# Kernel optimization log

Hardware: AMD Instinct MI355X
Metric: run time of the kernel (lower is better)

The kernel has to match this reference:

```python
"""Hybrid decoder trunk with parallel head groups (Hymba-style integration).

Each layer: RMSNorm -> one combined input projection whose columns are split among
three causal token mixers (S5 diagonal state space, chunked gMLP spatial gating,
multi-scale trailing mean pooling), each widened with a SiLU gate path of its own width
-> concatenation over head groups -> one output projection -> residual add.
A final RMSNorm follows the last layer.

Inputs : x (BATCH, SEQ, D_MODEL) float32 plus per-layer parameters stacked on a leading DEPTH axis.
Output : (BATCH, SEQ, D_MODEL)
"""
import math
import jax, jax.numpy as jnp
from jax import lax
import numpy as np

D_MODEL = 2048
BATCH = 4
SEQ = 8192
DEPTH = 2

MIX_WIDTH = D_MODEL
S5_WIDTH = MIX_WIDTH // 4
SGU_WIDTH = MIX_WIDTH // 2
POOL_WIDTH = MIX_WIDTH - S5_WIDTH - SGU_WIDTH
S5_GROUP_CH = 16
S5_GROUPS = S5_WIDTH // S5_GROUP_CH
S5_STATE = 64
DT_MIN = 0.001
DT_MAX = 0.1
CHUNK = 128
SGU_HEAD_DIM = 128
SGU_HEADS = SGU_WIDTH // SGU_HEAD_DIM
POOL_WINDOWS = (2, 4, 8, 16)
POOL_GROUPS = len(POOL_WINDOWS)
POOL_GROUP_CH = POOL_WIDTH // POOL_GROUPS
SPLIT_SIZES = (S5_WIDTH, SGU_WIDTH, SGU_WIDTH, POOL_WIDTH, S5_WIDTH, SGU_WIDTH, POOL_WIDTH)
IN_COLS = sum(SPLIT_SIZES)
SPLIT_POINTS = tuple(int(s) for s in np.cumsum(SPLIT_SIZES)[:-1])
RMS_EPS = 1e-6
LN_EPS = 1e-5


def rms_norm(x, g):
    xf = x.astype(jnp.float32)
    y = xf * lax.rsqrt(jnp.mean(xf * xf, axis=-1, keepdims=True) + RMS_EPS)
    return (y * g.astype(jnp.float32)).astype(x.dtype)


def s5_mixer(xa, lam_re, lam_im, b_re, b_im, c_re, c_im, d_skip, log_dt, w_glu, b_glu):
    bsz, seq, _ = xa.shape
    f32 = jnp.float32
    xg = xa.astype(f32).reshape(bsz, seq, S5_GROUPS, S5_GROUP_CH)
    lam = lax.complex(lam_re.astype(f32), lam_im.astype(f32))
    dt = jnp.exp(log_dt.astype(f32))[:, None]
    lam_bar = jnp.exp(lam * dt)
    b = lax.complex(b_re.astype(f32), b_im.astype(f32))
    b_bar = ((lam_bar - 1.0) / lam)[..., None] * b
    c = lax.complex(c_re.astype(f32), c_im.astype(f32))
    bu = jnp.einsum('blgh,gph->blgp', xg.astype(jnp.complex64), b_bar)
    a = jnp.broadcast_to(lam_bar, (1, seq) + lam_bar.shape)

    def combine(left, right):
        a_l, b_l = left
        a_r, b_r = right
        return a_r * a_l, a_r * b_l + b_r

    _, states = lax.associative_scan(combine, (a, bu), axis=1)
    y = jnp.einsum('blgp,ghp->blgh', states, c).real + d_skip.astype(f32) * xg
    y = jax.nn.gelu(y.reshape(bsz, seq, S5_WIDTH)).astype(xa.dtype)
    return y * jax.nn.sigmoid(y @ w_glu + b_glu)


def sgu_mixer(u, v, ln_g, ln_b, w_s, b_s):
    bsz, seq, _ = v.shape
    u = jax.nn.gelu(u)
    vf = jax.nn.gelu(v).astype(jnp.float32)
    mu = jnp.mean(vf, axis=-1, keepdims=True)
    var = jnp.mean(jnp.square(vf - mu), axis=-1, keepdims=True)
    vn = ((vf - mu) * lax.rsqrt(var + LN_EPS) * ln_g.astype(jnp.float32)
          + ln_b.astype(jnp.float32)).astype(v.dtype)
    vn = vn.reshape(bsz, seq // CHUNK, CHUNK, SGU_HEADS, SGU_HEAD_DIM)
    causal = jnp.tril(jnp.ones((CHUNK, CHUNK), dtype=bool))
    ws = jnp.where(causal[None], w_s, jnp.zeros_like(w_s))
    s = jnp.einsum('hts,bcshd->bcthd', ws, vn) + jnp.transpose(b_s)[:, :, None]
    return u * s.reshape(bsz, seq, SGU_WIDTH)


def pool_mixer(xc, w_pool, pool_scale):
    bsz, seq, _ = xc.shape
    xg = xc.astype(jnp.float32).reshape(bsz, seq, POOL_GROUPS, POOL_GROUP_CH)
    cs = jnp.cumsum(xg, axis=1)
    pos = jnp.arange(1, seq + 1, dtype=jnp.float32)[None, :, None]
    outs = []
    for g, w in enumerate(POOL_WINDOWS):
        c = cs[:, :, g]
        lagged = jnp.pad(c[:, :seq - w], ((0, 0), (w, 0), (0, 0)))
        mean = (c - lagged) / jnp.minimum(pos, float(w))
        outs.append(mean - xg[:, :, g])
    p = jnp.stack(outs, axis=2).astype(xc.dtype)
    y = jnp.einsum('blgc,gcd->blgd', p, w_pool).reshape(bsz, seq, POOL_WIDTH)
    return y * pool_scale


def setup_inputs(seed: int = 0) -> dict:
    key = jax.random.key(seed)
    ks = jax.random.split(key, 24)
    f32 = jnp.float32
    nrm = lambda k, shape: jax.random.normal(k, shape, dtype=f32)
    L, D = DEPTH, D_MODEL
    G, P, H = S5_GROUPS, S5_STATE, S5_GROUP_CH
    x = nrm(ks[0], (BATCH, SEQ, D))
    norm_g = 1.0 + 0.02 * nrm(ks[1], (L, D))
    w_in = nrm(ks[2], (L, D, IN_COLS)) * D ** -0.5
    lam_re = -0.5 + 0.01 * nrm(ks[3], (L, G, P))
    lam_im = math.pi * jnp.arange(P, dtype=f32)[None, None, :] + 0.01 * nrm(ks[4], (L, G, P))
    b_re = nrm(ks[5], (L, G, P, H)) * (2.0 * H) ** -0.5
    b_im = nrm(ks[6], (L, G, P, H)) * (2.0 * H) ** -0.5
    c_re = nrm(ks[7], (L, G, H, P)) * P ** -0.5
    c_im = nrm(ks[8], (L, G, H, P)) * P ** -0.5
    d_skip = nrm(ks[9], (L, G, H))
    log_dt = jax.random.uniform(ks[10], (L, G), dtype=f32,
                                minval=math.log(DT_MIN), maxval=math.log(DT_MAX))
    w_glu = nrm(ks[11], (L, S5_WIDTH, S5_WIDTH)) * S5_WIDTH ** -0.5
    b_glu = 0.01 * nrm(ks[12], (L, S5_WIDTH))
    ln_g = 1.0 + 0.02 * nrm(ks[13], (L, SGU_WIDTH))
    ln_b = 0.02 * nrm(ks[14], (L, SGU_WIDTH))
    w_s = nrm(ks[15], (L, SGU_HEADS, CHUNK, CHUNK)) * CHUNK ** -0.5
    b_s = 1.0 + 0.02 * nrm(ks[16], (L, SGU_HEADS, CHUNK))
    w_pool = nrm(ks[17], (L, POOL_GROUPS, POOL_GROUP_CH, POOL_GROUP_CH)) * POOL_GROUP_CH ** -0.5
    pool_scale = 1.0 + 0.1 * nrm(ks[18], (L, POOL_WIDTH))
    w_out = nrm(ks[19], (L, MIX_WIDTH, D)) * MIX_WIDTH ** -0.5
    final_g = 1.0 + 0.02 * nrm(ks[20], (D,))
    return {'x': x, 'norm_g': norm_g, 'w_in': w_in, 'lam_re': lam_re, 'lam_im': lam_im,
            'b_re': b_re, 'b_im': b_im, 'c_re': c_re, 'c_im': c_im, 'd_skip': d_skip,
            'log_dt': log_dt, 'w_glu': w_glu, 'b_glu': b_glu, 'ln_g': ln_g, 'ln_b': ln_b,
            'w_s': w_s, 'b_s': b_s, 'w_pool': w_pool, 'pool_scale': pool_scale,
            'w_out': w_out, 'final_g': final_g}


def reference(x, norm_g, w_in, lam_re, lam_im, b_re, b_im, c_re, c_im, d_skip, log_dt,
              w_glu, b_glu, ln_g, ln_b, w_s, b_s, w_pool, pool_scale, w_out, final_g):
    for i in range(DEPTH):
        h = rms_norm(x, norm_g[i])
        z = h @ w_in[i]
        xa, u, v, xc, ga, gb, gc = jnp.split(z, SPLIT_POINTS, axis=-1)
        ya = s5_mixer(xa, lam_re[i], lam_im[i], b_re[i], b_im[i], c_re[i], c_im[i],
                      d_skip[i], log_dt[i], w_glu[i], b_glu[i]) * jax.nn.silu(ga)
        yb = sgu_mixer(u, v, ln_g[i], ln_b[i], w_s[i], b_s[i]) * jax.nn.silu(gb)
        yc = pool_mixer(xc, w_pool[i], pool_scale[i]) * jax.nn.silu(gc)
        y = jnp.concatenate([ya.astype(x.dtype), yb.astype(x.dtype), yc.astype(x.dtype)], axis=-1)
        x = x + y @ w_out[i]
    return rms_norm(x, final_g)
```

## Files before the change

kernel.hip:

```cpp
#include <hip/hip_runtime.h>
#include <cstdio>
#include <cstdint>

#ifndef MK_MULTI
#define MK_MULTI 0
#endif

#define LAS __attribute__((address_space(3)))
#define GAS __attribute__((address_space(1)))
typedef unsigned short bf16_t;
typedef short bf16x8 __attribute__((ext_vector_type(8)));
typedef float f32x4 __attribute__((ext_vector_type(4)));
typedef float f32x2 __attribute__((ext_vector_type(2)));
typedef unsigned u32x4 __attribute__((ext_vector_type(4)));
typedef unsigned u32x2 __attribute__((ext_vector_type(2)));
typedef unsigned long long u64;

constexpr int DM = 2048, NB = 4, SEQ = 8192, DEPTH = 2, MTOK = NB * SEQ;
constexpr int S5W = 512, SGUW = 1024, POOLW = 512, INC = 5120;
constexpr int S5G = 32, S5H = 16, S5P = 64;
constexpr int NSEG = MTOK / 16, SEGB = SEQ / 16; constexpr int WA_ROWS = 3584, WB_ROWS = 1536;
constexpr float RMS_EPS = 1e-6f, LN_EPS = 1e-5f;
constexpr float SSQ_SCALE = 16777216.0f;

constexpr size_t MiB = 1u << 20;
constexpr size_t WS_CTL = 0, CTL_ZERO_BYTES = 64 * 1024;
constexpr size_t WS_SSQ = 1 * MiB;
constexpr size_t WS_POW = 2 * MiB;
constexpr size_t WS_BBAR = WS_POW + 640 * 1024;
constexpr size_t WS_PAR = 3 * MiB + 256 * 1024;
constexpr int PAR_BGLU = 0, PAR_LNG = 1024, PAR_LNB = 3072, PAR_BS = 5120, PAR_PSC = 7168, PAR_FG = 8192, PAR_N = 10240;
constexpr size_t WS_KT = 4 * MiB;
constexpr size_t WS_WEND = 5 * MiB;
constexpr size_t WS_WS5 = 9 * MiB;
constexpr size_t WS_WSG = 21 * MiB;
constexpr size_t WS_WGLU = 22 * MiB;
constexpr size_t WS_WPD = 23 * MiB;
constexpr size_t WS_WA = 24 * MiB;
constexpr size_t WS_WB = 52 * MiB;
constexpr size_t WS_WOUT = 64 * MiB;
constexpr size_t WS_XB = 80 * MiB;
constexpr size_t WS_XA = 208 * MiB;
constexpr size_t WS_GVT = 240 * MiB;
constexpr size_t WS_UG = 304 * MiB;
constexpr size_t WS_XC = 368 * MiB;
constexpr size_t WS_SG = 400 * MiB;
constexpr size_t WS_PF = 464 * MiB;
constexpr size_t WS_YG = 496 * MiB;
constexpr size_t WS_Y = 528 * MiB;
constexpr size_t WS_SE = 656 * MiB;
constexpr size_t WS_CARRY = 688 * MiB;
constexpr size_t WS_END = 704 * MiB;

__device__ __forceinline__ unsigned cvt_pk_bf16(float lo, float hi) { unsigned r; asm volatile("v_cvt_pk_bf16_f32 %0, %1, %2" : "=v"(r) : "v"(lo), "v"(hi)); return r; }
__device__ __forceinline__ unsigned f2bf_rne(float f) { unsigned u = __float_as_uint(f); return (u + 0x7fffu + ((u >> 16) & 1u)) >> 16; }
__device__ __forceinline__ unsigned pk_bf16_c(float lo, float hi) { return f2bf_rne(lo) | (f2bf_rne(hi) << 16); }
__device__ __forceinline__ float bf_lo(unsigned w) { return __uint_as_float(w << 16); }
__device__ __forceinline__ float bf_hi(unsigned w) { return __uint_as_float(w & 0xffff0000u); }
__device__ __forceinline__ float bf2f(bf16_t b) { return __uint_as_float(((unsigned)b) << 16); }
__device__ __forceinline__ float sigmoid_f(float x) { return __builtin_amdgcn_rcpf(1.0f + __builtin_amdgcn_exp2f(-1.4426950408889634f * x)); }
__device__ __forceinline__ float silu_f(float x) { return x * sigmoid_f(x); }
__device__ __forceinline__ float gelu_f(float x) {
    const float u = x * (1.0f + 0.044715f * x * x);
    return x * __builtin_amdgcn_rcpf(1.0f + __builtin_amdgcn_exp2f(-2.302208198f * u));
}
__device__ __forceinline__ float wave_sum(float v) {
#pragma unroll
    for (int o = 1; o < 64; o <<= 1) v += __shfl_xor(v, o);
    return v;
}

namespace pg8 {
constexpr int BM = 256, BK = 64, HALF = 128, HTB = HALF * BK * 2, STAGE_BYTES = 8 * HTB, NXCD = 8, WGM = 8;
__host__ __device__ __forceinline__ int lds_byte(int r, int c) { const int st = (r >> 4) * 2 + (c >> 5), rr = r & 15, cc = c & 31, ob = rr * 64 + cc * 2; return st * 1024 + (ob ^ (((ob >> 9) & 1) << 5)); }
__host__ __device__ __forceinline__ void stage_rc(int b, int& R, int& C) { const int st = b / 1024, sb = b % 1024, swz = sb ^ (((sb >> 9) & 1) << 5); R = (st >> 1) * 16 + swz / 64; C = (st & 1) * 32 + (swz % 64) / 2; }
__host__ __device__ __forceinline__ int perm32(int rho) { const int n = rho >> 4, i = rho & 15; return 8 * (i >> 2) + 4 * n + (i & 3); }

struct Unit { int pm, pn, type, cb; const char* A; const char* B; };
__device__ __forceinline__ void tile_of(int L, int nM, int nN, int& pm, int& pn) {
    const int nwg = nM * nN; int wgid = L; { const int q = nwg / NXCD, r = nwg % NXCD, xcd = wgid % NXCD, off = wgid / NXCD; wgid = (xcd < r ? xcd * (q + 1) : r * (q + 1) + (xcd - r) * q) + off; }
    const int nig = WGM * nN, gid = wgid / nig, fm = gid * WGM, gsz = (nM - fm) < WGM ? (nM - fm) : WGM;
    pm = fm + ((wgid % nig) % gsz); pn = (wgid % nig) / gsz;
}

template <class Epi, class Sched, bool ALIGN_EPI, bool SP2>
__device__ __forceinline__ void gemm_phase(LAS unsigned char* lds, const int wave_s, const int K, const int ldA, const int ldB, const Sched& S, const Epi& E) {
    int tid_ = (wave_s << 6) | (int)__builtin_amdgcn_mbcnt_hi(~0u, __builtin_amdgcn_mbcnt_lo(~0u, 0u)); asm volatile("" : "+v"(tid_));
    const int tid = tid_, wid = __builtin_amdgcn_readfirstlane(tid >> 6), lane = tid & 63, wr = wid >> 2, wc = wid & 3, fr = lane & 15, fq = lane >> 4;
    const int nt = K / BK;
    unsigned voffA[2], voffB[2];
#pragma unroll
    for (int i = 0; i < 2; ++i) { int R, C; stage_rc(tid * 16 + i * 8192, R, C); const int Rb = (R & ~31) + perm32(R & 31);
        voffA[i] = (unsigned)(R * ldA + C) * 2u; voffB[i] = (unsigned)(Rb * ldB + C) * 2u; }
    const size_t kstep = (size_t)(BK * 2);
    const size_t hstepA = (size_t)HALF * ldA * 2, hstepB = (size_t)HALF * ldB * 2;
    const unsigned ldsw = (unsigned)wid * 1024u;
    const int aoff = lds_byte(wr * 64 + fr, fq * 8), boff = lds_byte(wc * 32 + fr, fq * 8);
#define PG8_SA(b, h) (((b) * 2 + (h)) * HTB)
#define PG8_SB(b, h) ((4 + (b) * 2 + (h)) * HTB)
#define PG8_STAGE(bufoff, gbase, voff) do { _Pragma("unroll") for (int _i = 0; _i < 2; ++_i) \
        __builtin_amdgcn_global_load_lds((const unsigned*)((const char*)(gbase) + (voff)[_i]), (LAS unsigned*)(lds + (bufoff) + ldsw + _i * 8192), 16, 0, 0); } while (0)
#define PG8_LDA(dst, b, h) do { _Pragma("unroll") for (int m = 0; m < 4; ++m) _Pragma("unroll") for (int k = 0; k < 2; ++k) dst[m][k] = *(const LAS bf16x8*)(lds + PG8_SA(b, h) + aoff + m * 2048 + k * 1024); } while (0)
#define PG8_LDB(dst, b, h) do { _Pragma("unroll") for (int n = 0; n < 2; ++n) _Pragma("unroll") for (int k = 0; k < 2; ++k) dst[n][k] = *(const LAS bf16x8*)(lds + PG8_SB(b, h) + boff + n * 2048 + k * 1024); } while (0)
#define PG8_MMA(ai, bj, At, Bt) do { __builtin_amdgcn_s_setprio(1); _Pragma("unroll") for (int m = 0; m < 4; ++m) _Pragma("unroll") for (int n = 0; n < 2; ++n) _Pragma("unroll") for (int k = 0; k < 2; ++k) \
        acc[ai][bj][m][n] = __builtin_amdgcn_mfma_f32_16x16x32_bf16(Bt[n][k], At[m][k], acc[ai][bj][m][n], 0, 0, 0); __builtin_amdgcn_s_setprio(0); } while (0)
#define PG8_WAIT_V(n) asm volatile("s_waitcnt vmcnt(" #n ")" ::: "memory")
#define PG8_WAIT_L(n) asm volatile("s_waitcnt lgkmcnt(" #n ")" ::: "memory")
#define PG8_BAR __builtin_amdgcn_s_barrier()
#define PG8_SCHED __builtin_amdgcn_sched_barrier(0)
    Unit cur, nxt; int ui = 0;
    if (!S.next(0, cur)) return;
    f32x4 acc[2][2][4][2];
#pragma unroll
    for (int a = 0; a < 2; ++a)
#pragma unroll
        for (int b = 0; b < 2; ++b)
#pragma unroll
            for (int m = 0; m < 4; ++m)
#pragma unroll
                for (int n = 0; n < 2; ++n) acc[a][b][m][n] = (f32x4){0.f, 0.f, 0.f, 0.f};
    bf16x8 At[4][2], B0[2][2], B1[2][2];
    const char* cA = cur.A; const char* cB = cur.B;
    if constexpr (SP2) {
        PG8_STAGE(PG8_SB(0, 0), cB, voffB); PG8_STAGE(PG8_SB(0, 1), cB + hstepB, voffB); PG8_STAGE(PG8_SA(0, 0), cA, voffA); PG8_STAGE(PG8_SA(0, 1), cA + hstepA, voffA);
        if (wr == 1) PG8_BAR;
        PG8_WAIT_V(2); PG8_BAR;
        PG8_STAGE(PG8_SB(1, 0), cB + kstep, voffB); PG8_STAGE(PG8_SA(1, 0), cA + kstep, voffA); PG8_STAGE(PG8_SB(1, 1), cB + hstepB + kstep, voffB);
        PG8_WAIT_V(6); PG8_BAR;
    } else {
        PG8_STAGE(PG8_SB(0, 0), cB, voffB); PG8_STAGE(PG8_SA(0, 0), cA, voffA); PG8_STAGE(PG8_SB(0, 1), cB + hstepB, voffB); PG8_STAGE(PG8_SA(0, 1), cA + hstepA, voffA);
        if (wr == 1) PG8_BAR;
        PG8_WAIT_V(4); PG8_BAR;
        PG8_STAGE(PG8_SB(1, 0), cB + kstep, voffB); PG8_STAGE(PG8_SA(1, 0), cA + kstep, voffA); PG8_STAGE(PG8_SB(1, 1), cB + hstepB + kstep, voffB);
        PG8_WAIT_V(6); PG8_BAR;
    }
    for (;;) {
        const bool has_next = S.next(ui + 1, nxt);
        const char* nA = has_next ? nxt.A : cA; const char* nB = has_next ? nxt.B : cB;
        for (int t = 0; t < nt; t += 2) {
            const bool last = (t == nt - 2);
            const char* a1 = cA + (size_t)(t + 1) * kstep;
            const char* a2 = last ? nA : cA + (size_t)(t + 2) * kstep; const char* b2 = last ? nB : cB + (size_t)(t + 2) * kstep;
            const char* a3 = a2 + kstep; const char* b3 = b2 + kstep;
            if constexpr (SP2) {
            PG8_LDB(B0, 0, 0); PG8_LDB(B1, 0, 1); PG8_SCHED; PG8_LDA(At, 0, 0); PG8_STAGE(PG8_SA(1, 1), a1 + hstepA, voffA);
            PG8_WAIT_V(8); PG8_WAIT_L(0); PG8_BAR; PG8_MMA(0, 0, At, B0); PG8_MMA(0, 1, At, B1); PG8_BAR; PG8_SCHED;
            PG8_LDA(At, 0, 1); PG8_STAGE(PG8_SB(0, 0), b2, voffB); PG8_STAGE(PG8_SB(0, 1), b2 + hstepB, voffB); PG8_STAGE(PG8_SA(0, 0), a2, voffA);
            PG8_WAIT_V(8); PG8_WAIT_L(0); PG8_BAR; PG8_MMA(1, 0, At, B0); PG8_MMA(1, 1, At, B1); PG8_BAR; PG8_SCHED;
            PG8_LDB(B0, 1, 0); PG8_LDB(B1, 1, 1); PG8_SCHED; PG8_LDA(At, 1, 0); PG8_STAGE(PG8_SA(0, 1), a2 + hstepA, voffA);
            PG8_WAIT_V(8); PG8_WAIT_L(0); PG8_BAR; PG8_MMA(0, 0, At, B0); PG8_MMA(0, 1, At, B1); PG8_BAR; PG8_SCHED;
            PG8_LDA(At, 1, 1); PG8_STAGE(PG8_SB(1, 0), b3, voffB); PG8_STAGE(PG8_SB(1, 1), b3 + hstepB, voffB); PG8_STAGE(PG8_SA(1, 0), a3, voffA);
            PG8_WAIT_V(8); PG8_WAIT_L(0); PG8_BAR; PG8_MMA(1, 0, At, B0); PG8_MMA(1, 1, At, B1); PG8_BAR; PG8_SCHED;
            } else {
            PG8_LDB(B0, 0, 0); PG8_SCHED; PG8_LDA(At, 0, 0); PG8_STAGE(PG8_SA(1, 1), a1 + hstepA, voffA);
            PG8_WAIT_L(8); PG8_BAR; PG8_WAIT_L(0); PG8_MMA(0, 0, At, B0); PG8_BAR; PG8_SCHED;
            PG8_LDB(B1, 0, 1); PG8_STAGE(PG8_SB(0, 0), b2, voffB);
            PG8_BAR; PG8_WAIT_L(0); PG8_MMA(0, 1, At, B1); PG8_BAR;
            PG8_LDA(At, 0, 1); PG8_STAGE(PG8_SA(0, 0), a2, voffA);
            PG8_BAR; PG8_WAIT_L(0); PG8_MMA(1, 0, At, B0); PG8_BAR; PG8_SCHED;
            PG8_STAGE(PG8_SB(0, 1), b2 + hstepB, voffB);
            PG8_WAIT_V(6); PG8_BAR; PG8_MMA(1, 1, At, B1); PG8_BAR;
            PG8_LDB(B0, 1, 0); PG8_SCHED; PG8_LDA(At, 1, 0); PG8_STAGE(PG8_SA(0, 1), a2 + hstepA, voffA);
            PG8_WAIT_L(8); PG8_BAR; PG8_WAIT_L(0); PG8_MMA(0, 0, At, B0); PG8_BAR; PG8_SCHED;
            PG8_LDB(B1, 1, 1); PG8_STAGE(PG8_SB(1, 0), b3, voffB);
            PG8_BAR; PG8_WAIT_L(0); PG8_MMA(0, 1, At, B1); PG8_BAR;
            PG8_LDA(At, 1, 1); PG8_STAGE(PG8_SA(1, 0), a3, voffA);
            PG8_BAR; PG8_WAIT_L(0); PG8_MMA(1, 0, At, B0); PG8_BAR; PG8_SCHED;
            PG8_STAGE(PG8_SB(1, 1), b3 + hstepB, voffB);
            PG8_WAIT_V(6); PG8_BAR; PG8_MMA(1, 1, At, B1); PG8_BAR;
            }
        }
        if constexpr (ALIGN_EPI) { if (wr == 0) PG8_BAR; }
        E(acc, cur, wr, wc, fr, fq);
        if (!has_next) break;
#pragma unroll
        for (int a = 0; a < 2; ++a)
#pragma unroll
            for (int b = 0; b < 2; ++b)
#pragma unroll
                for (int m = 0; m < 4; ++m)
#pragma unroll
                    for (int n = 0; n < 2; ++n) acc[a][b][m][n] = (f32x4){0.f, 0.f, 0.f, 0.f};
        cur = nxt; cA = nA; cB = nB; ++ui;
        if constexpr (ALIGN_EPI) { if (wr == 1) PG8_BAR; }
    }
    PG8_WAIT_V(0);
    if constexpr (!ALIGN_EPI) { if (wr == 0) PG8_BAR; }
    PG8_BAR;
#undef PG8_SA
#undef PG8_SB
#undef PG8_STAGE
#undef PG8_LDA
#undef PG8_LDB
#undef PG8_MMA
#undef PG8_WAIT_V
#undef PG8_WAIT_L
#undef PG8_BAR
#undef PG8_SCHED
}
}
using pg8::Unit;

struct SchedIn {
    int G, c, l; const char* ws;
    __device__ __forceinline__ bool next(int i, Unit& u) const {
        const int L = i * G + c; const char* XB = ws + WS_XB;
        if (L < 1792) { pg8::tile_of(L, 128, 14, u.pm, u.pn);
            u.A = XB + (size_t)u.pm * 256 * DM * 2; u.B = ws + WS_WA + ((size_t)l * WA_ROWS + (size_t)u.pn * 256) * DM * 2;
            const int pn = u.pn;
            if (pn < 8) { u.type = 1; u.cb = 128 * pn; }
            else if (pn < 10) { u.type = 2; u.cb = 256 * (pn - 8); }
            else { u.type = 3; u.cb = 256 * (pn - 10); }
            return true; }
        const int L2 = L - 1792; if (L2 >= 768) return false;
        pg8::tile_of(L2, 6, 128, u.pm, u.pn);
        u.A = ws + WS_WB + ((size_t)l * WB_ROWS + (size_t)u.pm * 256) * DM * 2; u.B = XB + (size_t)u.pn * 256 * DM * 2;
        if (u.pm < 2) { u.type = 5; u.cb = 256 * u.pm; } else { u.type = 4; u.cb = 256 * (u.pm - 2); }
        return true;
    }
};
struct SchedMix {
    int G, c, l; const char* ws;
    __device__ __forceinline__ bool next(int i, Unit& u) const {
        const int L = i * G + c; if (L >= 256) return false;
        pg8::tile_of(L, 128, 2, u.pm, u.pn);
        u.type = 0; u.cb = 256 * u.pn; u.A = ws + WS_YG + (size_t)u.pm * 256 * 512 * 2; u.B = ws + WS_WGLU + ((size_t)l * 512 + (size_t)u.pn * 256) * 512 * 2;
        return true;
    }
};
struct SchedOut {
    int G, c, l; const char* ws;
    __device__ __forceinline__ bool next(int i, Unit& u) const {
        const int L = i * G + c; if (L >= 1024) return false;
        pg8::tile_of(L, 128, 8, u.pm, u.pn); u.type = 0; u.cb = 256 * u.pn;
        u.A = ws + WS_Y + (size_t)u.pm * 256 * DM * 2; u.B = ws + WS_WOUT + ((size_t)l * DM + (size_t)u.pn * 256) * DM * 2; return true;
    }
};

struct EpiIn {
    unsigned char* ws; int l;
    __device__ __forceinline__ float rstd_of(int row) const { const u64* ssq = (const u64*)(ws + WS_SSQ) + (size_t)l * MTOK; return rsqrtf((float)ssq[row] * (1.0f / (SSQ_SCALE * (float)DM)) + RMS_EPS); }
    __device__ __forceinline__ void operator()(const f32x4 (&acc)[2][2][4][2], const Unit& u, int wr, int wc, int fr, int fq) const {
        const int type = u.type;
        if (type >= 4) {
            const int col0 = u.pn * 256 + wc * 32 + 8 * fq;
            float cs[2][8];
#pragma unroll
            for (int bj = 0; bj < 2; ++bj)
#pragma unroll
                for (int e = 0; e < 8; ++e) cs[bj][e] = rstd_of(col0 + bj * 128 + e);
#pragma unroll
            for (int ai = 0; ai < 2; ++ai)
#pragma unroll
                for (int m = 0; m < 4; ++m) {
                    const int r = u.cb + ai * 128 + wr * 64 + m * 16 + fr; bf16_t* rowp = (bf16_t*)(ws + (type == 4 ? WS_GVT : WS_XA)) + (size_t)r * MTOK + col0;
#pragma unroll
                    for (int bj = 0; bj < 2; ++bj) { const f32x4 v0 = acc[ai][bj][m][0], v1 = acc[ai][bj][m][1]; u32x4 w;
                        float e[8] = {v0[0] * cs[bj][0], v0[1] * cs[bj][1], v0[2] * cs[bj][2], v0[3] * cs[bj][3], v1[0] * cs[bj][4], v1[1] * cs[bj][5], v1[2] * cs[bj][6], v1[3] * cs[bj][7]};
                        if (type == 4) {
#pragma unroll
                            for (int k = 0; k < 8; ++k) e[k] = gelu_f(e[k]); }
                        w.x = cvt_pk_bf16(e[0], e[1]); w.y = cvt_pk_bf16(e[2], e[3]); w.z = cvt_pk_bf16(e[4], e[5]); w.w = cvt_pk_bf16(e[6], e[7]);
                        *(u32x4*)(rowp + bj * 128) = w; }
                }
            return;
        }
        const int row0 = u.pm * 256 + wr * 64 + fr, cw = wc * 32 + 8 * fq;
        if (type == 1) {
#pragma unroll
            for (int ai = 0; ai < 2; ++ai)
#pragma unroll
                for (int m = 0; m < 4; ++m) { const int row = row0 + ai * 128 + m * 16; const float rs = rstd_of(row);
                    const f32x4 a0 = acc[ai][0][m][0] * rs, a1 = acc[ai][0][m][1] * rs, g0 = acc[ai][1][m][0] * rs, g1 = acc[ai][1][m][1] * rs; u32x4 w;
                    w.x = cvt_pk_bf16(gelu_f(a0[0]) * silu_f(g0[0]), gelu_f(a0[1]) * silu_f(g0[1])); w.y = cvt_pk_bf16(gelu_f(a0[2]) * silu_f(g0[2]), gelu_f(a0[3]) * silu_f(g0[3]));
                    w.z = cvt_pk_bf16(gelu_f(a1[0]) * silu_f(g1[0]), gelu_f(a1[1]) * silu_f(g1[1])); w.w = cvt_pk_bf16(gelu_f(a1[2]) * silu_f(g1[2]), gelu_f(a1[3]) * silu_f(g1[3]));
                    *(u32x4*)((bf16_t*)(ws + WS_UG) + (size_t)row * 1024 + u.cb + cw) = w; }
            return;
        }
        bf16_t* base = (bf16_t*)(ws + (type == 2 ? WS_XC : WS_SG)); const int ld = type == 3 ? 1024 : 512;
#pragma unroll
        for (int ai = 0; ai < 2; ++ai)
#pragma unroll
            for (int m = 0; m < 4; ++m) { const int row = row0 + ai * 128 + m * 16; const float rs = rstd_of(row); bf16_t* rowp = base + (size_t)row * ld + u.cb + cw;
#pragma unroll
                for (int bj = 0; bj < 2; ++bj) { f32x4 v0 = acc[ai][bj][m][0] * rs, v1 = acc[ai][bj][m][1] * rs;
                    if (type == 3) {
#pragma unroll
                        for (int e = 0; e < 4; ++e) { v0[e] = silu_f(v0[e]); v1[e] = silu_f(v1[e]); } }
                    u32x4 w; w.x = cvt_pk_bf16(v0[0], v0[1]); w.y = cvt_pk_bf16(v0[2], v0[3]); w.z = cvt_pk_bf16(v1[0], v1[1]); w.w = cvt_pk_bf16(v1[2], v1[3]);
                    *(u32x4*)(rowp + bj * 128) = w; } }
    }
};
struct EpiMix {
    unsigned char* ws; int l;
    __device__ __forceinline__ void operator()(const f32x4 (&acc)[2][2][4][2], const Unit& u, int wr, int wc, int fr, int fq) const {
        const int row0 = u.pm * 256 + wr * 64 + fr, cw = u.cb + wc * 32 + 8 * fq;
        const bf16_t* YG = (const bf16_t*)(ws + WS_YG); const bf16_t* SG = (const bf16_t*)(ws + WS_SG); bf16_t* Y = (bf16_t*)(ws + WS_Y);
        const float* bglu = (const float*)(ws + WS_PAR) + PAR_BGLU + l * S5W; const float* pscale = (const float*)(ws + WS_PAR) + PAR_PSC + l * POOLW;
        f32x4 cv[2][2];
#pragma unroll
        for (int bj = 0; bj < 2; ++bj)
#pragma unroll
            for (int n = 0; n < 2; ++n) cv[bj][n] = *(const f32x4*)((u.type == 0 ? bglu : pscale) + cw + bj * 128 + 4 * n);
#pragma unroll
        for (int ai = 0; ai < 2; ++ai)
#pragma unroll
            for (int m = 0; m < 4; ++m) { const int row = row0 + ai * 128 + m * 16;
#pragma unroll
                for (int bj = 0; bj < 2; ++bj) { const int col = cw + bj * 128; const f32x4 a0 = acc[ai][bj][m][0], a1 = acc[ai][bj][m][1]; float o[8];
                    if (u.type == 0) {
                        const u32x4 yg = *(const u32x4*)(YG + (size_t)row * 512 + col), sg = *(const u32x4*)(SG + (size_t)row * 1024 + col);
                        o[0] = bf_lo(yg.x) * sigmoid_f(a0[0] + cv[bj][0][0]) * bf_lo(sg.x); o[1] = bf_hi(yg.x) * sigmoid_f(a0[1] + cv[bj][0][1]) * bf_hi(sg.x);
                        o[2] = bf_lo(yg.y) * sigmoid_f(a0[2] + cv[bj][0][2]) * bf_lo(sg.y); o[3] = bf_hi(yg.y) * sigmoid_f(a0[3] + cv[bj][0][3]) * bf_hi(sg.y);
                        o[4] = bf_lo(yg.z) * sigmoid_f(a1[0] + cv[bj][1][0]) * bf_lo(sg.z); o[5] = bf_hi(yg.z) * sigmoid_f(a1[1] + cv[bj][1][1]) * bf_hi(sg.z);
                        o[6] = bf_lo(yg.w) * sigmoid_f(a1[2] + cv[bj][1][2]) * bf_lo(sg.w); o[7] = bf_hi(yg.w) * sigmoid_f(a1[3] + cv[bj][1][3]) * bf_hi(sg.w);
                        u32x4 w; w.x = cvt_pk_bf16(o[0], o[1]); w.y = cvt_pk_bf16(o[2], o[3]); w.z = cvt_pk_bf16(o[4], o[5]); w.w = cvt_pk_bf16(o[6], o[7]);
                        *(u32x4*)(Y + (size_t)row * DM + col) = w;
                    } else {
                        const u32x4 sg = *(const u32x4*)(SG + (size_t)row * 1024 + 512 + col);
                        o[0] = a0[0] * cv[bj][0][0] * bf_lo(sg.x); o[1] = a0[1] * cv[bj][0][1] * bf_hi(sg.x); o[2] = a0[2] * cv[bj][0][2] * bf_lo(sg.y); o[3] = a0[3] * cv[bj][0][3] * bf_hi(sg.y);
                        o[4] = a1[0] * cv[bj][1][0] * bf_lo(sg.z); o[5] = a1[1] * cv[bj][1][1] * bf_hi(sg.z); o[6] = a1[2] * cv[bj][1][2] * bf_lo(sg.w); o[7] = a1[3] * cv[bj][1][3] * bf_hi(sg.w);
                        u32x4 w; w.x = cvt_pk_bf16(o[0], o[1]); w.y = cvt_pk_bf16(o[2], o[3]); w.z = cvt_pk_bf16(o[4], o[5]); w.w = cvt_pk_bf16(o[6], o[7]);
                        *(u32x4*)(Y + (size_t)row * DM + 1536 + col) = w;
                    } } }
    }
};
struct EpiOut {
    unsigned char* ws; int l; int do_ssq;
    __device__ __forceinline__ void operator()(const f32x4 (&acc)[2][2][4][2], const Unit& u, int wr, int wc, int fr, int fq) const {
        const int row0 = u.pm * 256 + wr * 64 + fr, cw = u.cb + wc * 32 + 8 * fq;
        bf16_t* XB = (bf16_t*)(ws + WS_XB); u64* ssq_next = (u64*)(ws + WS_SSQ) + (size_t)(l + 1) * MTOK;
#pragma unroll
        for (int ai = 0; ai < 2; ++ai)
#pragma unroll
            for (int m = 0; m < 4; ++m) { const int row = row0 + ai * 128 + m * 16; float s = 0.f;
#pragma unroll
                for (int bj = 0; bj < 2; ++bj) { const size_t off = (size_t)row * DM + cw + bj * 128; const u32x4 xb = *(const u32x4*)(XB + off);
                    const f32x4 a0 = acc[ai][bj][m][0], a1 = acc[ai][bj][m][1];
                    const float v0 = bf_lo(xb.x) + a0[0], v1 = bf_hi(xb.x) + a0[1], v2 = bf_lo(xb.y) + a0[2], v3 = bf_hi(xb.y) + a0[3];
                    const float v4 = bf_lo(xb.z) + a1[0], v5 = bf_hi(xb.z) + a1[1], v6 = bf_lo(xb.w) + a1[2], v7 = bf_hi(xb.w) + a1[3];
                    u32x4 w; w.x = cvt_pk_bf16(v0, v1); w.y = cvt_pk_bf16(v2, v3); w.z = cvt_pk_bf16(v4, v5); w.w = cvt_pk_bf16(v6, v7);
                    *(u32x4*)(XB + off) = w;
                    s += (v0 * v0 + v1 * v1) + (v2 * v2 + v3 * v3) + (v4 * v4 + v5 * v5) + (v6 * v6 + v7 * v7); }
                s += __shfl_xor(s, 16); s += __shfl_xor(s, 32);
                if (fq == 0 && do_ssq) atomicAdd(ssq_next + row, (u64)(s * SSQ_SCALE)); }
    }
};

#define XB_TMO      128
#define XB_XCNT(j)  (256  + 64 * (j))
#define XB_XSUB(j)  (1280 + 64 * (j))
#define XB_XGEN(j)  (2304 + 64 * (j))
#define XB_TOP      3328
#define XB_TOPGEN   3392
#define XCD_BAR_WORDS 3456
#define XB_SPIN_CAP (1u << 18)
__device__ __forceinline__ unsigned xb_ld(unsigned* p)              { return __hip_atomic_load(p, __ATOMIC_RELAXED, __HIP_MEMORY_SCOPE_AGENT); }
__device__ __forceinline__ unsigned xb_add(unsigned* p, unsigned v) { return __hip_atomic_fetch_add(p, v, __ATOMIC_RELAXED, __HIP_MEMORY_SCOPE_AGENT); }
__device__ __forceinline__ unsigned xb_xcc_id() { return (unsigned)__builtin_amdgcn_s_getreg((3 << 11) | 20) & 0xFu; }
#define XB_SPIN(cond, bar) do { unsigned _sp = 0; while (cond) { __builtin_amdgcn_s_sleep(1); \
    if ((++_sp & 255u) == 0u) { if (xb_ld(&(bar)[XB_TMO])) break; if (_sp > XB_SPIN_CAP) { atomicAdd(&(bar)[XB_TMO], 1u); break; } } } } while (0)
struct XcdBarrier { unsigned* bar; unsigned x; volatile LAS unsigned* st; };
__device__ __forceinline__ XcdBarrier xcd_barrier_post(unsigned* bar, volatile LAS unsigned* st) {
    XcdBarrier b; b.bar = bar; b.x = xb_xcc_id(); b.st = st;
    if (threadIdx.x == 0) (void)xb_add(&bar[XB_XCNT(b.x)], 1u);
    return b;
}
__device__ __forceinline__ void xcd_barrier_complete(unsigned* bar, unsigned x, unsigned& nloc, unsigned& nx) {
    const unsigned G = gridDim.x * gridDim.y * gridDim.z;
    unsigned sum, cnt, mine, sp = 0u;
    for (;;) {
        sum = 0u; cnt = 0u; mine = 0u;
#pragma unroll
        for (unsigned j = 0; j < 16; ++j) { const unsigned c = xb_ld(&bar[XB_XCNT(j)]); sum += c; cnt += (c > 0u) ? 1u : 0u; mine = (j == x) ? c : mine; }
        if (sum == G) break;
        __builtin_amdgcn_s_sleep(1);
        if ((++sp & 255u) == 0u) { if (xb_ld(&bar[XB_TMO])) break; if (sp > XB_SPIN_CAP) { atomicAdd(&bar[XB_TMO], 1u); break; } }
    }
    nloc = mine > 0u ? mine : 1u; nx = cnt > 0u ? cnt : 1u;
}
__device__ __forceinline__ void xcd_barrier(const XcdBarrier& b) {
    asm volatile("s_waitcnt vmcnt(0)" ::: "memory");
    __syncthreads();
    if (threadIdx.x == 0) {
        unsigned* bar = b.bar;
        __builtin_amdgcn_s_waitcnt(0);
        unsigned nloc = b.st[0], nx = b.st[1];
        if (nloc == 0u) { xcd_barrier_complete(bar, b.x, nloc, nx); b.st[0] = nloc; b.st[1] = nx; }
        const unsigned old = xb_add(&bar[XB_XSUB(b.x)], 1u);
        const unsigned gen = old / nloc;
        if (old + 1u == (gen + 1u) * nloc) {
            __builtin_amdgcn_fence(__ATOMIC_RELEASE, "agent");
            asm volatile("s_waitcnt vmcnt(0)" ::: "memory");
            const unsigned og = xb_add(&bar[XB_TOP], 1u);
            const unsigned tg = og / nx;
            if (og + 1u == (tg + 1u) * nx) xb_add(&bar[XB_TOPGEN], 1u);
            else XB_SPIN(xb_ld(&bar[XB_TOPGEN]) == tg, bar);
            __builtin_amdgcn_fence(__ATOMIC_ACQUIRE, "agent");
            xb_add(&bar[XB_XGEN(b.x)], 1u);
            asm volatile("s_waitcnt vmcnt(0)" ::: "memory");
        } else {
            XB_SPIN(xb_ld(&bar[XB_XGEN(b.x)]) == gen, bar);
            __builtin_amdgcn_fence(__ATOMIC_ACQUIRE, "agent");
            asm volatile("s_waitcnt vmcnt(0)" ::: "memory");
        }
    }
    __syncthreads();
}

constexpr int NWAVES = 8, NTHR = 512;
constexpr int RING_BYTES = 131072, LDS_BYTES = 163840, LDSCTL_OFF = LDS_BYTES - 512;
struct Args { const float* in[21]; float* out; unsigned char* ws; int ph_lo, ph_hi; };
struct Frame {
    LAS unsigned char* lds; int tid, lane, wave, vcu, G, gw, NGW; unsigned char* ws;
};
__device__ __forceinline__ Frame mkframe(unsigned char* ws, LAS unsigned char* lds, int wave_s) {
    Frame F; int tid = (wave_s << 6) | (int)__builtin_amdgcn_mbcnt_hi(~0u, __builtin_amdgcn_mbcnt_lo(~0u, 0u)); asm volatile("" : "+v"(tid)); int bx = blockIdx.x, G = gridDim.x; asm volatile("" : "+s"(bx), "+s"(G));
    F.lds = lds; F.tid = tid; F.lane = tid & 63; F.wave = __builtin_amdgcn_readfirstlane(tid >> 6);
    F.G = G; F.vcu = (G % 8 == 0) ? (bx % 8) * (G / 8) + bx / 8 : bx;
    F.gw = F.vcu * 8 + F.wave; F.NGW = G * 8; F.ws = ws; return F;
}
#define MFMA16(a, b, c) __builtin_amdgcn_mfma_f32_16x16x32_bf16((a), (b), (c), 0, 0, 0)

constexpr int P0_SCR = 64 * 65 * 4;
__device__ __forceinline__ void p0_transpose64(const float* W, int K, int N, const float* gk, bf16_t* WT, int kb, int n0src, int rowdst, LAS float* scr, int lane) {
    const int k0 = 64 * kb, c4 = lane & 15, rsub = lane >> 4;
#pragma unroll 8
    for (int i = 0; i < 16; ++i) { const int kk = 4 * i + rsub; f32x4 v = *(const f32x4*)(W + (size_t)(k0 + kk) * N + n0src + 4 * c4); if (gk) v = v * gk[k0 + kk];
        scr[(4 * c4 + 0) * 65 + kk] = v[0]; scr[(4 * c4 + 1) * 65 + kk] = v[1]; scr[(4 * c4 + 2) * 65 + kk] = v[2]; scr[(4 * c4 + 3) * 65 + kk] = v[3]; }
    asm volatile("s_waitcnt lgkmcnt(0)" ::: "memory");
    const int ck = lane & 7;
#pragma unroll
    for (int j = 0; j < 8; ++j) { const int n = 8 * j + (lane >> 3); const LAS float* s = scr + n * 65 + 8 * ck;
        u32x4 o; o.x = cvt_pk_bf16(s[0], s[1]); o.y = cvt_pk_bf16(s[2], s[3]); o.z = cvt_pk_bf16(s[4], s[5]); o.w = cvt_pk_bf16(s[6], s[7]);
        *(u32x4*)(WT + (size_t)(rowdst + n) * K + k0 + 8 * ck) = o; }
    asm volatile("s_waitcnt lgkmcnt(0)" ::: "memory");
}
__device__ __forceinline__ void win_map(int s, int& isB, int& row) {
    isB = 0;
    if (s < 512) { isB = 1; row = s; }
    else if (s < 1536) { const int j = (s - 512) >> 7, i = (s - 512) & 127; row = 256 * j + i; }
    else if (s < 2560) { isB = 1; row = 512 + (s - 1536); }
    else if (s < 3072) row = 2048 + (s - 2560);
    else if (s < 3584) row = 2560 + (s - 3072);
    else if (s < 4608) { const int j = (s - 3584) >> 7, i = (s - 3584) & 127; row = 256 * j + 128 + i; }
    else row = 3072 + (s - 4608);
}
__device__ __forceinline__ void p0_prologue(const Frame& F, const Args& a) {
    const float* x = a.in[0]; const float* norm_g = a.in[1]; const float* w_in = a.in[2];
    const float *lam_re = a.in[3], *lam_im = a.in[4], *b_re = a.in[5], *b_im = a.in[6], *log_dt = a.in[10];
    const float *w_glu = a.in[11], *w_s = a.in[15], *w_pool = a.in[17], *w_out = a.in[19];
    unsigned char* ws = F.ws;
    LAS float* scr = (LAS float*)(F.lds + F.wave * P0_SCR);
    constexpr int I_IN = 32 * 72, I_Q = 32 * 16, I_OUT = 32 * 32, I_GLU = 8 * 8, I_L = I_IN + I_Q + I_OUT + I_GLU, I_ALL = 2 * I_L;
    for (int it = F.gw; it < I_ALL; it += F.NGW) {
        int r = it; const int l = r / I_L; r -= l * I_L;
        if (r < I_Q) {
            const int kb = r >> 4, nb = r & 15, dq = 32 * nb, g = dq >> 7, k0 = 64 * kb, cc = F.lane & 15, qq = F.lane >> 4, row = 2048 + dq;
            bf16_t* WT = (bf16_t*)(ws + WS_WA) + (size_t)l * WA_ROWS * DM;
            f32x4 accq[4][2];
#pragma unroll
            for (int mt = 0; mt < 4; ++mt) { accq[mt][0] = (f32x4){0.f, 0.f, 0.f, 0.f}; accq[mt][1] = (f32x4){0.f, 0.f, 0.f, 0.f}; }
#pragma unroll
            for (int ks = 0; ks < 4; ++ks) {
                bf16x8 bq[2];
#pragma unroll
                for (int nt = 0; nt < 2; ++nt) { const float* wp = w_pool + (((size_t)l * 4 + g) * 128 + 32 * ks + 8 * qq) * 128 + (dq & 127) + 16 * nt + cc; u32x4 p;
                    p.x = pk_bf16_c(wp[0], wp[128]); p.y = pk_bf16_c(wp[256], wp[384]); p.z = pk_bf16_c(wp[512], wp[640]); p.w = pk_bf16_c(wp[768], wp[896]); bq[nt] = __builtin_bit_cast(bf16x8, p); }
#pragma unroll
                for (int mt = 0; mt < 4; ++mt) { const int k = k0 + 16 * mt + cc; const float gs = norm_g[l * DM + k];
                    const f32x4* ap = (const f32x4*)(w_in + ((size_t)l * DM + k) * INC + 2560 + 128 * g + 32 * ks + 8 * qq); const f32x4 a0 = ap[0] * gs, a1 = ap[1] * gs; u32x4 p;
                    p.x = pk_bf16_c(a0[0], a0[1]); p.y = pk_bf16_c(a0[2], a0[3]); p.z = pk_bf16_c(a1[0], a1[1]); p.w = pk_bf16_c(a1[2], a1[3]); const bf16x8 aq = __builtin_bit_cast(bf16x8, p);
                    accq[mt][0] = MFMA16(aq, bq[0], accq[mt][0]); accq[mt][1] = MFMA16(aq, bq[1], accq[mt][1]); } }
#pragma unroll
            for (int mt = 0; mt < 4; ++mt)
#pragma unroll
                for (int nt = 0; nt < 2; ++nt) { u32x2 o; o.x = cvt_pk_bf16(accq[mt][nt][0], accq[mt][nt][1]); o.y = cvt_pk_bf16(accq[mt][nt][2], accq[mt][nt][3]);
                    *(u32x2*)(WT + (size_t)(row + 16 * nt + cc) * DM + k0 + 16 * mt + 4 * qq) = o; }
            continue; }
        r -= I_Q;
        if (r < I_IN) { const int kb = r / 72, j = r % 72, sb = 64 * (j < 40 ? j : j + 8); int isB, row; win_map(sb, isB, row);
            bf16_t* dst = isB ? (bf16_t*)(ws + WS_WB) + (size_t)l * WB_ROWS * DM : (bf16_t*)(ws + WS_WA) + (size_t)l * WA_ROWS * DM;
            p0_transpose64(w_in + (size_t)l * DM * INC, DM, INC, norm_g + l * DM, dst, kb, sb, row, scr, F.lane); continue; }
        r -= I_IN;
        if (r < I_OUT) { const int kb = r >> 5, nb = r & 31;
            p0_transpose64(w_out + (size_t)l * DM * DM, DM, DM, nullptr, (bf16_t*)(ws + WS_WOUT) + (size_t)l * DM * DM, kb, 64 * nb, 64 * nb, scr, F.lane); continue; }
        r -= I_OUT;
        { const int kb = r >> 3, nb = r & 7;
            p0_transpose64(w_glu + (size_t)l * 512 * 512, 512, 512, nullptr, (bf16_t*)(ws + WS_WGLU) + (size_t)l * 512 * 512, kb, 64 * nb, 64 * nb, scr, F.lane); }
    }
    { bf16_t* XB = (bf16_t*)(ws + WS_XB); u64* ssq0 = (u64*)(ws + WS_SSQ);
      for (int m = F.gw; m < MTOK; m += F.NGW) {
          const f32x4* xr = (const f32x4*)(x + (size_t)m * DM) + F.lane; u32x2* o = (u32x2*)(XB + (size_t)m * DM) + F.lane; float s = 0.f;
#pragma unroll
          for (int j = 0; j < 8; ++j) { const f32x4 v = xr[64 * j]; s += (v[0] * v[0] + v[1] * v[1]) + (v[2] * v[2] + v[3] * v[3]);
              u32x2 w; w.x = cvt_pk_bf16(v[0], v[1]); w.y = cvt_pk_bf16(v[2], v[3]); o[64 * j] = w; }
          s = wave_sum(s);
          if (F.lane == 0) ssq0[m] = (u64)(s * SSQ_SCALE);
      } }
    const int gt = F.vcu * NTHR + F.tid, NGT = F.G * NTHR;
    { u64* ssq = (u64*)(ws + WS_SSQ) + MTOK; for (int i = gt; i < 2 * MTOK; i += NGT) ssq[i] = 0ull; }
    { float* PAR = (float*)(ws + WS_PAR);
      for (int i = gt; i < PAR_N; i += NGT) { float v;
          if (i < PAR_LNG) v = a.in[12][i - PAR_BGLU]; else if (i < PAR_LNB) v = a.in[13][i - PAR_LNG]; else if (i < PAR_BS) v = a.in[14][i - PAR_LNB];
          else if (i < PAR_PSC) v = a.in[16][i - PAR_BS]; else if (i < PAR_FG) v = a.in[18][i - PAR_PSC]; else v = a.in[20][i - PAR_FG];
          PAR[i] = v; } }
    { bf16_t* WSG = (bf16_t*)(ws + WS_WSG);
      for (int i = gt; i < 2 * 8 * 128 * 128; i += NGT) { const int s = i & 127, t = (i >> 7) & 127; WSG[i] = (bf16_t)(cvt_pk_bf16(s <= t ? w_s[i] : 0.f, 0.f) & 0xffffu); }
    }
    { f32x2* POW = (f32x2*)(ws + WS_POW); f32x2* BBAR = (f32x2*)(ws + WS_BBAR);
      for (int e = gt; e < 2 * S5G * S5P * 17; e += NGT) { const int i = e / 17, n = e - 17 * i; const double dt = exp((double)log_dt[i >> 6]);
          const double mg = exp((double)lam_re[i] * dt * n), th = (double)lam_im[i] * dt * n; POW[e] = (f32x2){(float)(mg * cos(th)), (float)(mg * sin(th))}; }
      for (int i = gt; i < 2 * S5G * S5P; i += NGT) { const int lg = i >> 6;
          const double dt = exp((double)log_dt[lg]), lr = (double)lam_re[i], li = (double)lam_im[i];
          const double mg = exp(lr * dt), th = li * dt, nr = mg * cos(th) - 1.0, ni = mg * sin(th), den = lr * lr + li * li;
          const double qr = (nr * lr + ni * li) / den, qi = (ni * lr - nr * li) / den;
          for (int h = 0; h < 16; ++h) { const double br = (double)b_re[(size_t)i * 16 + h], bi = (double)b_im[(size_t)i * 16 + h];
              BBAR[(size_t)i * 16 + h] = (f32x2){(float)(qr * br - qi * bi), (float)(qr * bi + qi * br)}; } } }
}
__device__ __forceinline__ void s5_tables_a(const Frame& F, const Args& a) {
    const float *c_re = a.in[7], *c_im = a.in[8], *d_skip = a.in[9];
    unsigned char* ws = F.ws; const f32x2* POW = (const f32x2*)(ws + WS_POW); const f32x2* BBAR = (const f32x2*)(ws + WS_BBAR);
    const int gt = F.vcu * NTHR + F.tid, NGT = F.G * NTHR;
    float* KT = (float*)(ws + WS_KT);
    for (int i = gt; i < 2 * S5G * 16 * 256; i += NGT) {
        const int h2 = i & 15, h = (i >> 4) & 15, d = (i >> 8) & 15, lg = i >> 12; float s = 0.f;
        for (int p = 0; p < 64; ++p) { const f32x2 pw = POW[((size_t)lg * 64 + p) * 17 + d], bb = BBAR[((size_t)lg * 64 + p) * 16 + h2];
            const float cr = c_re[((size_t)lg * 16 + h) * 64 + p], ci = c_im[((size_t)lg * 16 + h) * 64 + p];
            const float zr = pw.x * bb.x - pw.y * bb.y, zi = pw.x * bb.y + pw.y * bb.x; s += cr * zr - ci * zi; }
        if (d == 0 && h == h2) s += d_skip[lg * 16 + h];
        KT[i] = s; }
    bf16_t* WEND = (bf16_t*)(ws + WS_WEND);
    for (int i = gt; i < 2 * S5G * 128 * 256; i += NGT) {
        const int t = i & 15, h = (i >> 4) & 15, p2 = (i >> 8) & 127, lg = i >> 15, p = p2 & 63;
        const f32x2 pw = POW[((size_t)lg * 64 + p) * 17 + (15 - t)], bb = BBAR[((size_t)lg * 64 + p) * 16 + h];
        const float v = p2 < 64 ? pw.x * bb.x - pw.y * bb.y : pw.x * bb.y + pw.y * bb.x;
        WEND[i] = (bf16_t)(cvt_pk_bf16(v, 0.f) & 0xffffu); }
    bf16_t* WS5 = (bf16_t*)(ws + WS_WS5);
    for (int i = gt; i < 2 * S5G * 256 * 128; i += NGT) {
        const int p2 = i & 127, row = (i >> 7) & 255, lg = i >> 15, p = p2 & 63, rr = row >> 4, t = 4 * (rr >> 2) + ((row >> 2) & 3), h = 4 * (rr & 3) + (row & 3);
        const f32x2 pw = POW[((size_t)lg * 64 + p) * 17 + (t + 1)];
        const float cr = c_re[((size_t)lg * 16 + h) * 64 + p], ci = c_im[((size_t)lg * 16 + h) * 64 + p];
        const float v = p2 < 64 ? cr * pw.x - ci * pw.y : -(cr * pw.y + ci * pw.x);
        WS5[((size_t)lg * 256 + row) * 384 + 256 + p2] = (bf16_t)(cvt_pk_bf16(v, 0.f) & 0xffffu); }
}
__device__ __forceinline__ void s5_tables_b(const Frame& F) {
    unsigned char* ws = F.ws; const float* KT = (const float*)(ws + WS_KT); bf16_t* WS5 = (bf16_t*)(ws + WS_WS5);
    const int gt = F.vcu * NTHR + F.tid, NGT = F.G * NTHR;
    for (int i = gt; i < 2 * S5G * 256 * 256; i += NGT) {
        const int k = i & 255, row = (i >> 8) & 255, lg = i >> 16, rr = row >> 4, t = 4 * (rr >> 2) + ((row >> 2) & 3), h = 4 * (rr & 3) + (row & 3), h2 = k >> 4, t2 = k & 15;
        const float v = t2 <= t ? KT[(((size_t)lg * 16 + (t - t2)) * 16 + h) * 16 + h2] : 0.f;
        WS5[((size_t)lg * 256 + row) * 384 + k] = (bf16_t)(cvt_pk_bf16(v, 0.f) & 0xffffu); }
}

__device__ __forceinline__ void p2_ln(const Frame& F, const float* ln_g, const float* ln_b, bf16_t* DST) {
    bf16_t* GVT = (bf16_t*)(F.ws + WS_GVT);
    LAS float* red = (LAS float*)F.lds;
    LAS float* stat = (LAS float*)(F.lds + 32768);
    const int o = F.tid & 15, r0 = F.tid >> 4;
    for (int c = F.vcu; c < MTOK / 128; c += F.G) {
        bf16_t* gp = GVT + (size_t)r0 * MTOK + c * 128 + 8 * o; bf16_t* dp = DST + (size_t)r0 * MTOK + c * 128 + 8 * o;
        float s[8], q[8];
#pragma unroll
        for (int j = 0; j < 8; ++j) { s[j] = 0.f; q[j] = 0.f; }
#pragma unroll 4
        for (int i = 0; i < 32; ++i) { const u32x4 v = *(const u32x4*)(gp + (size_t)(32 * i) * MTOK);
            const float e0 = bf_lo(v.x), e1 = bf_hi(v.x), e2 = bf_lo(v.y), e3 = bf_hi(v.y), e4 = bf_lo(v.z), e5 = bf_hi(v.z), e6 = bf_lo(v.w), e7 = bf_hi(v.w);
            s[0] += e0; q[0] += e0 * e0; s[1] += e1; q[1] += e1 * e1; s[2] += e2; q[2] += e2 * e2; s[3] += e3; q[3] += e3 * e3;
            s[4] += e4; q[4] += e4 * e4; s[5] += e5; q[5] += e5 * e5; s[6] += e6; q[6] += e6 * e6; s[7] += e7; q[7] += e7 * e7; }
#pragma unroll
        for (int j = 0; j < 8; ++j) { red[(r0 * 128 + 8 * o + j) * 2] = s[j]; red[(r0 * 128 + 8 * o + j) * 2 + 1] = q[j]; }
        __syncthreads();
        if (F.tid < 128) { float ss = 0.f, qq = 0.f;
            for (int r = 0; r < 32; ++r) { ss += red[(r * 128 + F.tid) * 2]; qq += red[(r * 128 + F.tid) * 2 + 1]; }
            const float mean = ss * (1.0f / 1024.0f), var = fmaxf(qq * (1.0f / 1024.0f) - mean * mean, 0.f);
            stat[F.tid * 2] = mean; stat[F.tid * 2 + 1] = rsqrtf(var + LN_EPS); }
        __syncthreads();
        float mu[8], rs[8];
#pragma unroll
        for (int j = 0; j < 8; ++j) { mu[j] = stat[(8 * o + j) * 2]; rs[j] = stat[(8 * o + j) * 2 + 1]; }
#pragma unroll 4
        for (int i = 0; i < 32; ++i) { const int ch = 32 * i + r0; const float g = ln_g[ch], b = ln_b[ch]; const u32x4 v = *(const u32x4*)(gp + (size_t)(32 * i) * MTOK); u32x4 w;
            w.x = cvt_pk_bf16((bf_lo(v.x) - mu[0]) * rs[0] * g + b, (bf_hi(v.x) - mu[1]) * rs[1] * g + b);
            w.y = cvt_pk_bf16((bf_lo(v.y) - mu[2]) * rs[2] * g + b, (bf_hi(v.y) - mu[3]) * rs[3] * g + b);
            w.z = cvt_pk_bf16((bf_lo(v.z) - mu[4]) * rs[4] * g + b, (bf_hi(v.z) - mu[5]) * rs[5] * g + b);
            w.w = cvt_pk_bf16((bf_lo(v.w) - mu[6]) * rs[6] * g + b, (bf_hi(v.w) - mu[7]) * rs[7] * g + b);
            *(u32x4*)(dp + (size_t)(32 * i) * MTOK) = w; }
        __syncthreads();
    }
}
constexpr int SGU_ROWB = 272;
constexpr int SGU_TILE = 128 * SGU_ROWB;
__device__ __forceinline__ void m1_sgu(const Frame& F, int layer) {
    const bf16_t* GVT = (const bf16_t*)(F.ws + WS_GVT); const bf16_t* UG = (const bf16_t*)(F.ws + WS_UG); bf16_t* Y = (bf16_t*)(F.ws + WS_Y);
    const bf16_t* WSG = (const bf16_t*)(F.ws + WS_WSG) + (size_t)layer * 8 * 128 * 128;
    const float* PAR = (const float*)(F.ws + WS_PAR);
    const float* ln_g = PAR + PAR_LNG + layer * SGUW; const float* ln_b = PAR + PAR_LNB + layer * SGUW; const float* b_s = PAR + PAR_BS + layer * 1024;
    LAS float* red = (LAS float*)F.lds;
    LAS float* stat = (LAS float*)(F.lds + 32768);
    LAS unsigned char* tiles = F.lds + 36864;
    const int o = F.tid & 15, r0 = F.tid >> 4, c = F.lane & 15, q = F.lane >> 4, w = F.wave;
    for (int ch = F.vcu; ch < MTOK / 128; ch += F.G) {
        const bf16_t* gp = GVT + (size_t)r0 * MTOK + ch * 128 + 8 * o;
        { float s[8], qq[8];
#pragma unroll
          for (int j = 0; j < 8; ++j) { s[j] = 0.f; qq[j] = 0.f; }
#pragma unroll 8
          for (int i = 0; i < 32; ++i) { const u32x4 v = *(const u32x4*)(gp + (size_t)(32 * i) * MTOK);
              const float e0 = bf_lo(v.x), e1 = bf_hi(v.x), e2 = bf_lo(v.y), e3 = bf_hi(v.y), e4 = bf_lo(v.z), e5 = bf_hi(v.z), e6 = bf_lo(v.w), e7 = bf_hi(v.w);
              s[0] += e0; qq[0] += e0 * e0; s[1] += e1; qq[1] += e1 * e1; s[2] += e2; qq[2] += e2 * e2; s[3] += e3; qq[3] += e3 * e3;
              s[4] += e4; qq[4] += e4 * e4; s[5] += e5; qq[5] += e5 * e5; s[6] += e6; qq[6] += e6 * e6; s[7] += e7; qq[7] += e7 * e7; }
#pragma unroll
          for (int j = 0; j < 8; ++j) { red[(r0 * 128 + 8 * o + j) * 2] = s[j]; red[(r0 * 128 + 8 * o + j) * 2 + 1] = qq[j]; } }
        __syncthreads();
        if (F.tid < 128) { float ss = 0.f, q2 = 0.f;
            for (int r = 0; r < 32; ++r) { ss += red[(r * 128 + F.tid) * 2]; q2 += red[(r * 128 + F.tid) * 2 + 1]; }
            const float mean = ss * (1.0f / 1024.0f), var = fmaxf(q2 * (1.0f / 1024.0f) - mean * mean, 0.f);
            stat[F.tid * 2] = mean; stat[F.tid * 2 + 1] = rsqrtf(var + LN_EPS); }
        __syncthreads();
        float mu[8], rs[8];
#pragma unroll
        for (int j = 0; j < 8; ++j) { mu[j] = stat[(8 * o + j) * 2]; rs[j] = stat[(8 * o + j) * 2 + 1]; }
        u32x4 stg[4]; bf16x8 wnx[4];
#pragma unroll
        for (int i = 0; i < 4; ++i) stg[i] = *(const u32x4*)(gp + (size_t)(32 * i) * MTOK);
        { const int t0n = 16 * (w & 7);
#pragma unroll
          for (int ks = 0; ks < 4; ++ks) wnx[ks] = *(const bf16x8*)(WSG + ((size_t)0 * 128 + t0n + c) * 128 + 8 * q + 32 * ks); }
#pragma unroll 1
        for (int h = 0; h < 8; ++h) {
            LAS unsigned char* tile = tiles + (h & 1) * SGU_TILE;
#pragma unroll
            for (int i = 0; i < 4; ++i) { const int d = r0 + 32 * i, chn = h * 128 + d, rho = 16 * ((d >> 2) & 7) + 4 * (d >> 5) + (d & 3); const float g = ln_g[chn], b = ln_b[chn]; u32x4 wv;
                wv.x = cvt_pk_bf16((bf_lo(stg[i].x) - mu[0]) * rs[0] * g + b, (bf_hi(stg[i].x) - mu[1]) * rs[1] * g + b);
                wv.y = cvt_pk_bf16((bf_lo(stg[i].y) - mu[2]) * rs[2] * g + b, (bf_hi(stg[i].y) - mu[3]) * rs[3] * g + b);
                wv.z = cvt_pk_bf16((bf_lo(stg[i].z) - mu[4]) * rs[4] * g + b, (bf_hi(stg[i].z) - mu[5]) * rs[5] * g + b);
                wv.w = cvt_pk_bf16((bf_lo(stg[i].w) - mu[6]) * rs[6] * g + b, (bf_hi(stg[i].w) - mu[7]) * rs[7] * g + b);
                *(LAS u32x4*)(tile + rho * SGU_ROWB + 16 * o) = wv; }
            const int tt = (w + h) & 7, t0 = 16 * tt, nks = (tt >> 1) + 1;
            const int m = ch * 128 + t0 + c;
            bf16x8 wcur[4];
#pragma unroll
            for (int ks = 0; ks < 4; ++ks) wcur[ks] = wnx[ks];
            u32x4 ugv[4];
#pragma unroll
            for (int j = 0; j < 4; ++j) ugv[j] = *(const u32x4*)(UG + (size_t)m * 1024 + h * 128 + 32 * q + 8 * j);
            if (h < 7) { const int t0n = 16 * ((w + h + 1) & 7);
#pragma unroll
                for (int i = 0; i < 4; ++i) stg[i] = *(const u32x4*)(gp + (size_t)((h + 1) * 128 + 32 * i) * MTOK);
#pragma unroll
                for (int ks = 0; ks < 4; ++ks) wnx[ks] = *(const bf16x8*)(WSG + ((size_t)(h + 1) * 128 + t0n + c) * 128 + 8 * q + 32 * ks); }
            __syncthreads();
            f32x4 acc[8];
#pragma unroll
            for (int r = 0; r < 8; ++r) acc[r] = (f32x4){0.f, 0.f, 0.f, 0.f};
            const LAS unsigned char* ab = tile + c * SGU_ROWB + 16 * q;
#pragma unroll
            for (int ks = 0; ks < 4; ++ks) { if (ks < nks) {
#pragma unroll
                for (int r = 0; r < 8; ++r) { const bf16x8 av = *(const LAS bf16x8*)(ab + (16 * r) * SGU_ROWB + 64 * ks); acc[r] = MFMA16(av, wcur[ks], acc[r]); } } }
            const float bs = b_s[h * 128 + t0 + c];
#pragma unroll
            for (int j = 0; j < 4; ++j) { const int col = h * 128 + 32 * q + 8 * j; const u32x4 ug = ugv[j]; u32x4 wv;
                wv.x = cvt_pk_bf16((acc[2 * j][0] + bs) * bf_lo(ug.x), (acc[2 * j][1] + bs) * bf_hi(ug.x)); wv.y = cvt_pk_bf16((acc[2 * j][2] + bs) * bf_lo(ug.y), (acc[2 * j][3] + bs) * bf_hi(ug.y));
                wv.z = cvt_pk_bf16((acc[2 * j + 1][0] + bs) * bf_lo(ug.z), (acc[2 * j + 1][1] + bs) * bf_hi(ug.z)); wv.w = cvt_pk_bf16((acc[2 * j + 1][2] + bs) * bf_lo(ug.w), (acc[2 * j + 1][3] + bs) * bf_hi(ug.w));
                *(u32x4*)(Y + (size_t)m * DM + 512 + col) = wv; }
        }
        __syncthreads();
    }
}
constexpr int WE_ROWB = 528;
__device__ __forceinline__ void m1_send(const Frame& F, int layer) {
    const bf16_t* WEND = (const bf16_t*)(F.ws + WS_WEND) + (size_t)layer * S5G * 128 * 256;
    const bf16_t* XAT = (const bf16_t*)(F.ws + WS_XA); float* SE = (float*)(F.ws + WS_SE);
    const int c = F.lane & 15, q = F.lane >> 4, w = F.wave;
    for (int it = F.vcu; it < S5G * 8; it += F.G) {
        const int g = it & 31, rg = it >> 5;
        const bf16_t* xb = XAT + (size_t)(16 * g + (q >> 1)) * MTOK + 8 * (q & 1);
        bf16x8 bx[2][8];
#pragma unroll
        for (int s = 0; s < 2; ++s)
#pragma unroll
            for (int ks = 0; ks < 8; ++ks) bx[s][ks] = *(const bf16x8*)(xb + (size_t)(2 * ks) * MTOK + (size_t)((16 * rg + 2 * w + s) * 16 + c) * 16);
#pragma unroll
        for (int i = 0; i < 8; ++i) { const int e = F.tid + 512 * i, row = e >> 5, ch = e & 31;
            *(LAS u32x4*)(F.lds + row * WE_ROWB + 16 * ch) = *(const u32x4*)(WEND + ((size_t)g * 128 + row) * 256 + 8 * ch); }
        __syncthreads();
#pragma unroll
        for (int s = 0; s < 2; ++s) { const int seg = (16 * rg + 2 * w + s) * 16 + c;
#pragma unroll
            for (int r = 0; r < 8; ++r) { f32x4 acc = (f32x4){0.f, 0.f, 0.f, 0.f};
#pragma unroll
                for (int ks = 0; ks < 8; ++ks) { const bf16x8 aw = *(const LAS bf16x8*)(F.lds + (16 * r + c) * WE_ROWB + 64 * ks + 16 * q); acc = MFMA16(aw, bx[s][ks], acc); }
                *(f32x4*)(SE + ((size_t)seg * 32 + g) * 128 + 16 * r + 4 * q) = acc; } }
        __syncthreads();
    }
}
template <int W> __device__ __forceinline__ void pool_item(const Frame& F, int layer, int r4, int g) {
    constexpr int R = 8;
    const bf16_t* Q = (const bf16_t*)(F.ws + WS_XC); const bf16_t* SG = (const bf16_t*)(F.ws + WS_SG); bf16_t* Y = (bf16_t*)(F.ws + WS_Y);
    const float* psc = (const float*)(F.ws + WS_PAR) + PAR_PSC + layer * POOLW;
    const int o16 = F.lane & 15, sub = F.lane >> 4, m0 = (r4 * 4 + sub) * R, tl0 = m0 & (SEQ - 1), col = g * 128 + 8 * o16;
    u32x4 xs[W - 1 + R];
#pragma unroll
    for (int k = 0; k < W - 1 + R; ++k) { const int tl = tl0 - (W - 1) + k;
        xs[k] = tl >= 0 ? *(const u32x4*)(Q + (size_t)(m0 - (W - 1) + k) * 512 + col) : (u32x4){0u, 0u, 0u, 0u}; }
    const f32x4 p0 = *(const f32x4*)(psc + col), p1 = *(const f32x4*)(psc + col + 4);
    float S[8];
#pragma unroll
    for (int e = 0; e < 8; ++e) S[e] = 0.f;
#pragma unroll
    for (int k = 0; k < W - 1; ++k) { S[0] += bf_lo(xs[k].x); S[1] += bf_hi(xs[k].x); S[2] += bf_lo(xs[k].y); S[3] += bf_hi(xs[k].y); S[4] += bf_lo(xs[k].z); S[5] += bf_hi(xs[k].z); S[6] += bf_lo(xs[k].w); S[7] += bf_hi(xs[k].w); }
#pragma unroll
    for (int i = 0; i < R; ++i) { const u32x4 xv = xs[i + W - 1];
        const float xe[8] = {bf_lo(xv.x), bf_hi(xv.x), bf_lo(xv.y), bf_hi(xv.y), bf_lo(xv.z), bf_hi(xv.z), bf_lo(xv.w), bf_hi(xv.w)};
#pragma unroll
        for (int e = 0; e < 8; ++e) S[e] += xe[e];
        const int cnt = tl0 + i + 1 < W ? tl0 + i + 1 : W; const float inv = 1.0f / (float)cnt;
        const u32x4 sg = *(const u32x4*)(SG + (size_t)(m0 + i) * 1024 + 512 + col); u32x4 wv;
        wv.x = cvt_pk_bf16((S[0] * inv - xe[0]) * p0[0] * bf_lo(sg.x), (S[1] * inv - xe[1]) * p0[1] * bf_hi(sg.x));
        wv.y = cvt_pk_bf16((S[2] * inv - xe[2]) * p0[2] * bf_lo(sg.y), (S[3] * inv - xe[3]) * p0[3] * bf_hi(sg.y));
        wv.z = cvt_pk_bf16((S[4] * inv - xe[4]) * p1[0] * bf_lo(sg.z), (S[5] * inv - xe[5]) * p1[1] * bf_hi(sg.z));
        wv.w = cvt_pk_bf16((S[6] * inv - xe[6]) * p1[2] * bf_lo(sg.w), (S[7] * inv - xe[7]) * p1[3] * bf_hi(sg.w));
        *(u32x4*)(Y + (size_t)(m0 + i) * DM + 1536 + col) = wv;
        const u32x4 ov = xs[i];
        S[0] -= bf_lo(ov.x); S[1] -= bf_hi(ov.x); S[2] -= bf_lo(ov.y); S[3] -= bf_hi(ov.y); S[4] -= bf_lo(ov.z); S[5] -= bf_hi(ov.z); S[6] -= bf_lo(ov.w); S[7] -= bf_hi(ov.w); }
}
__device__ __forceinline__ void p2_pool(const Frame& F, int layer) {
    for (int it = F.gw; it < (MTOK / 32) * 4; it += F.NGW) { const int g = it & 3, r4 = it >> 2;
        if (g == 0) pool_item<2>(F, layer, r4, 0); else if (g == 1) pool_item<4>(F, layer, r4, 1); else if (g == 2) pool_item<8>(F, layer, r4, 2); else pool_item<16>(F, layer, r4, 3); }
}

constexpr int CAR_ROWB = 272;
__device__ __forceinline__ void m3_s5(const Frame& F, int layer) {
    const f32x2* POW = (const f32x2*)(F.ws + WS_POW); const float* SE = (const float*)(F.ws + WS_SE);
    const bf16_t* WS5 = (const bf16_t*)(F.ws + WS_WS5) + (size_t)layer * S5G * 256 * 384;
    const bf16_t* XAT = (const bf16_t*)(F.ws + WS_XA); bf16_t* YG = (bf16_t*)(F.ws + WS_YG);
    LAS unsigned char* car = F.lds;
    LAS f32x2* ends = (LAS f32x2*)(F.lds + 256 * CAR_ROWB);
    const int c = F.lane & 15, q = F.lane >> 4, w = F.wave, p = F.lane, sc = F.wave;
    for (int it = F.vcu; it < NB * S5G * 2; it += F.G) {
        const int b = it >> 6, g = (it >> 1) & 31, half = it & 1;
        { const f32x2 l16 = POW[(((size_t)layer * S5G + g) * 64 + p) * 17 + 16];
          const float* e0 = SE + ((size_t)(b * SEGB + sc * 64) * 32 + g) * 128 + p;
          float er[64], ei[64];
          const bool need = sc < 4 * (half + 1);
          if (need) {
#pragma unroll
              for (int j = 0; j < 64; ++j) { er[j] = e0[(size_t)j * 4096]; ei[j] = e0[(size_t)j * 4096 + 64]; } }
          else {
#pragma unroll
              for (int j = 0; j < 64; ++j) { er[j] = 0.f; ei[j] = 0.f; } }
          float sr = 0.f, si = 0.f;
#pragma unroll
          for (int j = 0; j < 64; ++j) { const float nr = l16.x * sr - l16.y * si + er[j], ni = l16.x * si + l16.y * sr + ei[j]; sr = nr; si = ni; }
          ends[sc * 64 + p] = (f32x2){sr, si};
          float mr = l16.x, mi = l16.y;
#pragma unroll
          for (int k = 0; k < 6; ++k) { const float tr = mr * mr - mi * mi, ti = 2.f * mr * mi; mr = tr; mi = ti; }
          __syncthreads();
          float cr = 0.f, ci = 0.f;
          for (int k = 0; k < sc; ++k) { const f32x2 e = ends[k * 64 + p]; const float nr = mr * cr - mi * ci + e.x, ni = mr * ci + mi * cr + e.y; cr = nr; ci = ni; }
          if ((sc >> 2) == half) { sr = cr; si = ci; LAS unsigned char* rowp = car + ((sc & 3) * 64) * CAR_ROWB + 2 * p;
#pragma unroll
              for (int j = 0; j < 64; ++j) { *(LAS bf16_t*)(rowp + j * CAR_ROWB) = (bf16_t)f2bf_rne(sr); *(LAS bf16_t*)(rowp + j * CAR_ROWB + 128) = (bf16_t)f2bf_rne(si);
                  const float nr = l16.x * sr - l16.y * si + er[j], ni = l16.x * si + l16.y * sr + ei[j]; sr = nr; si = ni; } }
          __syncthreads(); }
        bf16x8 aw[2][12];
#pragma unroll
        for (int rr = 0; rr < 2; ++rr)
#pragma unroll
            for (int ks = 0; ks < 12; ++ks) aw[rr][ks] = *(const bf16x8*)(WS5 + ((size_t)g * 256 + 16 * (2 * w + rr) + c) * 384 + 32 * ks + 8 * q);
        const bf16_t* xw = XAT + (size_t)(16 * g + 2 * w + (q >> 1)) * MTOK + 8 * (q & 1);
        const int segbase = b * SEGB + half * 256;
        LAS unsigned char* xfr = F.lds + 256 * CAR_ROWB + 4096;
        u32x4 pre[4];
#pragma unroll
        for (int s = 0; s < 4; ++s) pre[s] = *(const u32x4*)(xw + (size_t)(segbase + s * 16 + c) * 16);
#pragma unroll 1
        for (int sg4 = 0; sg4 < 4; ++sg4) {
#pragma unroll
            for (int s = 0; s < 4; ++s) *(LAS u32x4*)(xfr + ((s * 8 + w) * 64 + F.lane) * 16) = pre[s];
            if (sg4 < 3) {
#pragma unroll
                for (int s = 0; s < 4; ++s) pre[s] = *(const u32x4*)(xw + (size_t)(segbase + (4 * (sg4 + 1) + s) * 16 + c) * 16); }
            __syncthreads();
#pragma unroll
            for (int s = 0; s < 4; ++s) { const int st = 4 * sg4 + s, seg = segbase + st * 16 + c;
                f32x4 a0 = (f32x4){0.f, 0.f, 0.f, 0.f}, a1 = (f32x4){0.f, 0.f, 0.f, 0.f};
#pragma unroll
                for (int ks = 0; ks < 4; ++ks) { const bf16x8 bc = *(const LAS bf16x8*)(car + (st * 16 + c) * CAR_ROWB + 64 * ks + 16 * q); a0 = MFMA16(aw[0][8 + ks], bc, a0); a1 = MFMA16(aw[1][8 + ks], bc, a1); }
#pragma unroll
                for (int ks = 0; ks < 8; ++ks) { const bf16x8 bx = *(const LAS bf16x8*)(xfr + ((s * 8 + ks) * 64 + F.lane) * 16); a0 = MFMA16(aw[0][ks], bx, a0); a1 = MFMA16(aw[1][ks], bx, a1); }
                const int m = seg * 16 + 4 * (w >> 1) + q; u32x4 o;
                o.x = cvt_pk_bf16(gelu_f(a0[0]), gelu_f(a0[1])); o.y = cvt_pk_bf16(gelu_f(a0[2]), gelu_f(a0[3])); o.z = cvt_pk_bf16(gelu_f(a1[0]), gelu_f(a1[1])); o.w = cvt_pk_bf16(gelu_f(a1[2]), gelu_f(a1[3]));
                *(u32x4*)(YG + (size_t)m * 512 + 16 * g + 8 * (w & 1)) = o; }
            __syncthreads();
        }
        __syncthreads();
    }
}

__device__ __forceinline__ void p_final(const Frame& F, float* out, const float* final_g) {
    const u64* ssq = (const u64*)(F.ws + WS_SSQ) + 2 * (size_t)MTOK; const bf16_t* XB = (const bf16_t*)(F.ws + WS_XB);
    for (int m = F.gw; m < MTOK; m += F.NGW) {
        const float rs = rsqrtf((float)ssq[m] * (1.0f / (SSQ_SCALE * (float)DM)) + RMS_EPS);
        const u32x4* xr = (const u32x4*)(XB + (size_t)m * DM) + F.lane; f32x4* orow = (f32x4*)(out + (size_t)m * DM) + 2 * F.lane; const f32x4* gr = (const f32x4*)final_g + 2 * F.lane;
#pragma unroll
        for (int j = 0; j < 4; ++j) { const u32x4 v = xr[64 * j]; const f32x4 g0 = gr[128 * j], g1 = gr[128 * j + 1];
            orow[128 * j] = (f32x4){bf_lo(v.x) * rs * g0[0], bf_hi(v.x) * rs * g0[1], bf_lo(v.y) * rs * g0[2], bf_hi(v.y) * rs * g0[3]};
            orow[128 * j + 1] = (f32x4){bf_lo(v.z) * rs * g1[0], bf_hi(v.z) * rs * g1[1], bf_lo(v.w) * rs * g1[2], bf_hi(v.w) * rs * g1[3]}; }
    }
}

constexpr int N_PHASES = 12;
#ifndef PROBE_PHASE
#define PROBE_PHASE (-1)
#endif
#ifndef PROBE_REPS
#define PROBE_REPS 1
#endif
#ifndef PROBE_SUB
#define PROBE_SUB 0
#endif
__global__ void __launch_bounds__(NTHR, 2) hybrid_fwd(Args args) {
    extern __shared__ __attribute__((aligned(16))) unsigned char lds_raw[];
    LAS unsigned char* lds = (LAS unsigned char*)lds_raw;
    volatile LAS unsigned* MISC = (volatile LAS unsigned*)(lds + LDSCTL_OFF);
    if (threadIdx.x < 64) MISC[threadIdx.x] = 0u;
    const int wave_s = __builtin_amdgcn_readfirstlane(threadIdx.x >> 6);
    __syncthreads();
    unsigned char* ws0 = args.ws;
    XcdBarrier bar; bar.bar = (unsigned*)(ws0 + WS_CTL) + 1024; bar.x = 0; bar.st = nullptr;
#if !MK_MULTI
    bar = xcd_barrier_post((unsigned*)(ws0 + WS_CTL) + 1024, MISC + 8);
#endif
#pragma unroll 1
    for (int ph = args.ph_lo; ph < args.ph_hi; ++ph) {
        const int l = ph == 0 ? 0 : (ph - 1) / 5, sub = ph == 0 ? 0 : (ph == N_PHASES - 1 ? 6 : 1 + (ph - 1) % 5);
        const int nrep = (ph == PROBE_PHASE) ? PROBE_REPS : 1;
#pragma unroll 1
        for (int rep = 0; rep < nrep; ++rep) {
            unsigned char* ws = ws0; asm volatile("" : "+s"(ws));
            int bx = blockIdx.x, gx = gridDim.x; asm volatile("" : "+s"(bx), "+s"(gx));
            if (sub == 0) { const Frame F = mkframe(ws, lds, wave_s); p0_prologue(F, args); }
            else if (sub == 1) {
                if (l == 0 && rep == 0) { const Frame F = mkframe(ws, lds, wave_s); s5_tables_a(F, args); }
                SchedIn S{gx, bx, l, (const char*)ws};
                EpiIn E{ws, l};
                pg8::gemm_phase<EpiIn, SchedIn, true, true>(lds, wave_s, DM, DM, DM, S, E);
            } else if (sub == 2) {
                const Frame F = mkframe(ws, lds, wave_s);
                if (l == 0 && rep == 0) s5_tables_b(F);
                if (PROBE_SUB == 0 || PROBE_SUB == 1 || rep == 0) m1_sgu(F, l);
                if (PROBE_SUB == 0 || PROBE_SUB == 2 || rep == 0) m1_send(F, l);
                if (PROBE_SUB == 0 || PROBE_SUB == 3 || rep == 0) p2_pool(F, l);
            } else if (sub == 3) { const Frame F = mkframe(ws, lds, wave_s); m3_s5(F, l); }
            else if (sub == 4) {
                SchedMix S{gx, bx, l, (const char*)ws};
                EpiMix E{ws, l};
                pg8::gemm_phase<EpiMix, SchedMix, true, true>(lds, wave_s, 512, 512, 512, S, E);
            } else if (sub == 5) {
                SchedOut S{gx, bx, l, (const char*)ws};
                EpiOut E{ws, l, rep == 0 ? 1 : 0};
                pg8::gemm_phase<EpiOut, SchedOut, true, true>(lds, wave_s, DM, DM, DM, S, E);
            } else { const Frame F = mkframe(ws, lds, wave_s); p_final(F, args.out, (const float*)(ws + WS_PAR) + PAR_FG); }
#if !MK_MULTI
            if (rep + 1 < nrep) xcd_barrier(bar);
#endif
        }
#if !MK_MULTI
        if (ph + 1 < args.ph_hi) xcd_barrier(bar);
#endif
    }
}

extern "C" void kernel_launch(void* const* d_in, const int* in_sizes, int n_in, void* d_out, int out_size, void* d_ws, size_t ws_size, hipStream_t stream) {
    static int grid = 0;
    if (grid == 0) {
        if (n_in != 21 || in_sizes[0] != MTOK * DM || out_size != MTOK * DM || ws_size < WS_END) { fprintf(stderr, "kernel_launch: unexpected shapes (n_in %d, in0 %d, out %d, ws %zu)\n", n_in, n_in > 0 ? in_sizes[0] : -1, out_size, ws_size); grid = -1; return; }
        int dev = 0, cus = 0, per_cu = 0;
        if (hipGetDevice(&dev) != hipSuccess || hipDeviceGetAttribute(&cus, hipDeviceAttributeMultiprocessorCount, dev) != hipSuccess) { grid = -1; return; }
        if (hipFuncSetAttribute((const void*)hybrid_fwd, hipFuncAttributeMaxDynamicSharedMemorySize, LDS_BYTES) != hipSuccess) { fprintf(stderr, "kernel_launch: hipFuncSetAttribute failed\n"); grid = -1; return; }
        if (hipOccupancyMaxActiveBlocksPerMultiprocessor(&per_cu, (const void*)hybrid_fwd, NTHR, LDS_BYTES) != hipSuccess || per_cu < 1) { fprintf(stderr, "kernel_launch: occupancy query says %d blocks per CU\n", per_cu); per_cu = 1; }
        (void)hipGetLastError();
        grid = cus;
    }
    if (grid < 0) return;
    (void)hipMemsetAsync((char*)d_ws + WS_CTL, 0, CTL_ZERO_BYTES, stream);
    Args a{};
    for (int i = 0; i < 21; ++i) a.in[i] = (const float*)d_in[i];
    a.out = (float*)d_out; a.ws = (unsigned char*)d_ws;
#if MK_MULTI
    for (int ph = 0; ph < N_PHASES; ++ph) { a.ph_lo = ph; a.ph_hi = ph + 1; hipLaunchKernelGGL(hybrid_fwd, dim3(grid), dim3(NTHR), LDS_BYTES, stream, a); }
#else
    a.ph_lo = 0; a.ph_hi = N_PHASES;
    void* kargs[] = {&a};
    hipError_t e = hipLaunchCooperativeKernel((const void*)hybrid_fwd, dim3(grid), dim3(NTHR), kargs, LDS_BYTES, stream);
    if (e != hipSuccess) fprintf(stderr, "kernel_launch: cooperative launch failed: %s (grid %d)\n", hipGetErrorString(e), grid);
#endif
}
```

Before: 2.302 ms.

## Fuse LayerNorm stats into GEMM epilogue, cache rstd in LDS, restructure SGU and prologue

```diff
diff --git a/kernel.hip b/kernel.hip
--- a/kernel.hip
+++ b/kernel.hip
@@ -50,7 +50,9 @@
 constexpr size_t WS_Y = 528 * MiB;
 constexpr size_t WS_SE = 656 * MiB;
 constexpr size_t WS_CARRY = 688 * MiB;
-constexpr size_t WS_END = 704 * MiB;
+constexpr size_t WS_LNS = 704 * MiB;
+constexpr size_t WS_END = 706 * MiB;
+constexpr float LNS_SCALE = 1073741824.0f;
 
 __device__ __forceinline__ unsigned cvt_pk_bf16(float lo, float hi) { unsigned r; asm volatile("v_cvt_pk_bf16_f32 %0, %1, %2" : "=v"(r) : "v"(lo), "v"(hi)); return r; }
 __device__ __forceinline__ unsigned f2bf_rne(float f) { unsigned u = __float_as_uint(f); return (u + 0x7fffu + ((u >> 16) & 1u)) >> 16; }
@@ -64,11 +66,16 @@
     const float u = x * (1.0f + 0.044715f * x * x);
     return x * __builtin_amdgcn_rcpf(1.0f + __builtin_amdgcn_exp2f(-2.302208198f * u));
 }
-__device__ __forceinline__ float wave_sum(float v) {
-#pragma unroll
-    for (int o = 1; o < 64; o <<= 1) v += __shfl_xor(v, o);
-    return v;
-}
+__device__ __forceinline__ float gelu_silu_f(float a, float g) {
+    const float u = a * (1.0f + 0.044715f * a * a);
+    const float ea = __builtin_amdgcn_exp2f(-2.302208198f * u), eg = __builtin_amdgcn_exp2f(-1.4426950408889634f * g);
+    return a * g * __builtin_amdgcn_rcpf((1.0f + ea) * (1.0f + eg));
+}
+template <int CTRL> __device__ __forceinline__ float dpp_f(float v) { return __int_as_float(__builtin_amdgcn_update_dpp(0, __float_as_int(v), CTRL, 0xf, 0xf, false)); }
+__device__ __forceinline__ float row16_sum(float v) { v += dpp_f<0x128>(v); v += dpp_f<0x124>(v); v += dpp_f<0x122>(v); v += dpp_f<0x121>(v); return v; }
+__device__ __forceinline__ float xor16_add(float v) { return v + __int_as_float(__builtin_amdgcn_ds_swizzle(__float_as_int(v), 0x401F)); }
+__device__ __forceinline__ float xor32_add(float v) { const auto r = __builtin_amdgcn_permlane32_swap(__float_as_uint(v), __float_as_uint(v), false, false); return __uint_as_float(r[0]) + __uint_as_float(r[1]); }
+__device__ __forceinline__ float wave_sum(float v) { return xor32_add(xor16_add(row16_sum(v))); }
 
 namespace pg8 {
 constexpr int BM = 256, BK = 64, HALF = 128, HTB = HALF * BK * 2, STAGE_BYTES = 8 * HTB, NXCD = 8, WGM = 8;
@@ -85,7 +92,7 @@
 
 template <class Epi, class Sched, bool ALIGN_EPI, bool SP2>
 __device__ __forceinline__ void gemm_phase(LAS unsigned char* lds, const int wave_s, const int K, const int ldA, const int ldB, const Sched& S, const Epi& E) {
-    int tid_ = (wave_s << 6) | (int)__builtin_amdgcn_mbcnt_hi(~0u, __builtin_amdgcn_mbcnt_lo(~0u, 0u)); asm volatile("" : "+v"(tid_));
+    int tid_; asm volatile("v_mbcnt_lo_u32_b32 %0, -1, 0\n\tv_mbcnt_hi_u32_b32 %0, -1, %0" : "=v"(tid_)); tid_ |= wave_s << 6;
     const int tid = tid_, wid = __builtin_amdgcn_readfirstlane(tid >> 6), lane = tid & 63, wr = wid >> 2, wc = wid & 3, fr = lane & 15, fq = lane >> 4;
     const int nt = K / BK;
     unsigned voffA[2], voffB[2];
@@ -238,31 +245,40 @@
 };
 
 struct EpiIn {
-    unsigned char* ws; int l;
-    __device__ __forceinline__ float rstd_of(int row) const { const u64* ssq = (const u64*)(ws + WS_SSQ) + (size_t)l * MTOK; return rsqrtf((float)ssq[row] * (1.0f / (SSQ_SCALE * (float)DM)) + RMS_EPS); }
+    unsigned char* ws; int l; const LAS float* rtab; int rbase;
+    __device__ __forceinline__ float rstd_of(int row) const { if (rbase < 0) { const u64* ssq = (const u64*)(ws + WS_SSQ) + (size_t)l * MTOK; return rsqrtf((float)ssq[row] * (1.0f / (SSQ_SCALE * (float)DM)) + RMS_EPS); } return rtab[row - rbase]; }
     __device__ __forceinline__ void operator()(const f32x4 (&acc)[2][2][4][2], const Unit& u, int wr, int wc, int fr, int fq) const {
         const int type = u.type;
         if (type >= 4) {
             const int col0 = u.pn * 256 + wc * 32 + 8 * fq;
-            float cs[2][8];
-#pragma unroll
-            for (int bj = 0; bj < 2; ++bj)
-#pragma unroll
-                for (int e = 0; e < 8; ++e) cs[bj][e] = rstd_of(col0 + bj * 128 + e);
-#pragma unroll
-            for (int ai = 0; ai < 2; ++ai)
-#pragma unroll
-                for (int m = 0; m < 4; ++m) {
-                    const int r = u.cb + ai * 128 + wr * 64 + m * 16 + fr; bf16_t* rowp = (bf16_t*)(ws + (type == 4 ? WS_GVT : WS_XA)) + (size_t)r * MTOK + col0;
-#pragma unroll
-                    for (int bj = 0; bj < 2; ++bj) { const f32x4 v0 = acc[ai][bj][m][0], v1 = acc[ai][bj][m][1]; u32x4 w;
-                        float e[8] = {v0[0] * cs[bj][0], v0[1] * cs[bj][1], v0[2] * cs[bj][2], v0[3] * cs[bj][3], v1[0] * cs[bj][4], v1[1] * cs[bj][5], v1[2] * cs[bj][6], v1[3] * cs[bj][7]};
+            bf16_t* dstb = (bf16_t*)(ws + (type == 4 ? WS_GVT : WS_XA));
+            unsigned long long* lns = (unsigned long long*)(ws + WS_LNS) + (size_t)l * MTOK * 2;
+#pragma unroll
+            for (int bj = 0; bj < 2; ++bj) {
+                float cs[8], sm[8], sq[8];
+#pragma unroll
+                for (int e = 0; e < 8; ++e) { cs[e] = rstd_of(col0 + bj * 128 + e); sm[e] = 0.f; sq[e] = 0.f; }
+#pragma unroll
+                for (int ai = 0; ai < 2; ++ai)
+#pragma unroll
+                    for (int m = 0; m < 4; ++m) {
+                        const int r = u.cb + ai * 128 + wr * 64 + m * 16 + fr; bf16_t* rowp = dstb + (size_t)r * MTOK + col0 + bj * 128;
+                        const f32x4 v0 = acc[ai][bj][m][0], v1 = acc[ai][bj][m][1]; u32x4 w;
+                        float e[8] = {v0[0] * cs[0], v0[1] * cs[1], v0[2] * cs[2], v0[3] * cs[3], v1[0] * cs[4], v1[1] * cs[5], v1[2] * cs[6], v1[3] * cs[7]};
                         if (type == 4) {
 #pragma unroll
-                            for (int k = 0; k < 8; ++k) e[k] = gelu_f(e[k]); }
+                            for (int k = 0; k < 8; ++k) { e[k] = gelu_f(e[k]); sm[k] += e[k]; sq[k] += e[k] * e[k]; } }
                         w.x = cvt_pk_bf16(e[0], e[1]); w.y = cvt_pk_bf16(e[2], e[3]); w.z = cvt_pk_bf16(e[4], e[5]); w.w = cvt_pk_bf16(e[6], e[7]);
-                        *(u32x4*)(rowp + bj * 128) = w; }
-                }
+                        *(u32x4*)rowp = w; __builtin_amdgcn_sched_barrier(0); }
+                if (type == 4) {
+#pragma unroll
+                    for (int k = 0; k < 8; ++k) {
+                        { sm[k] = row16_sum(sm[k]); sq[k] = row16_sum(sq[k]); } }
+                    { float pick = 0.f;
+#pragma unroll
+                      for (int k = 0; k < 8; ++k) { pick = (fr == k) ? sm[k] : pick; pick = (fr == 8 + k) ? sq[k] : pick; }
+                      atomicAdd(lns + (size_t)(col0 + bj * 128 + (fr & 7)) * 2 + (fr >> 3), (unsigned long long)(long long)(pick * LNS_SCALE)); } }
+            }
             return;
         }
         const int row0 = u.pm * 256 + wr * 64 + fr, cw = wc * 32 + 8 * fq;
@@ -272,8 +288,8 @@
 #pragma unroll
                 for (int m = 0; m < 4; ++m) { const int row = row0 + ai * 128 + m * 16; const float rs = rstd_of(row);
                     const f32x4 a0 = acc[ai][0][m][0] * rs, a1 = acc[ai][0][m][1] * rs, g0 = acc[ai][1][m][0] * rs, g1 = acc[ai][1][m][1] * rs; u32x4 w;
-                    w.x = cvt_pk_bf16(gelu_f(a0[0]) * silu_f(g0[0]), gelu_f(a0[1]) * silu_f(g0[1])); w.y = cvt_pk_bf16(gelu_f(a0[2]) * silu_f(g0[2]), gelu_f(a0[3]) * silu_f(g0[3]));
-                    w.z = cvt_pk_bf16(gelu_f(a1[0]) * silu_f(g1[0]), gelu_f(a1[1]) * silu_f(g1[1])); w.w = cvt_pk_bf16(gelu_f(a1[2]) * silu_f(g1[2]), gelu_f(a1[3]) * silu_f(g1[3]));
+                    w.x = cvt_pk_bf16(gelu_silu_f(a0[0], g0[0]), gelu_silu_f(a0[1], g0[1])); w.y = cvt_pk_bf16(gelu_silu_f(a0[2], g0[2]), gelu_silu_f(a0[3], g0[3]));
+                    w.z = cvt_pk_bf16(gelu_silu_f(a1[0], g1[0]), gelu_silu_f(a1[1], g1[1])); w.w = cvt_pk_bf16(gelu_silu_f(a1[2], g1[2]), gelu_silu_f(a1[3], g1[3]));
                     *(u32x4*)((bf16_t*)(ws + WS_UG) + (size_t)row * 1024 + u.cb + cw) = w; }
             return;
         }
@@ -330,6 +346,7 @@
     __device__ __forceinline__ void operator()(const f32x4 (&acc)[2][2][4][2], const Unit& u, int wr, int wc, int fr, int fq) const {
         const int row0 = u.pm * 256 + wr * 64 + fr, cw = u.cb + wc * 32 + 8 * fq;
         bf16_t* XB = (bf16_t*)(ws + WS_XB); u64* ssq_next = (u64*)(ws + WS_SSQ) + (size_t)(l + 1) * MTOK;
+        float pick[2] = {0.f, 0.f};
 #pragma unroll
         for (int ai = 0; ai < 2; ++ai)
 #pragma unroll
@@ -342,8 +359,11 @@
                     u32x4 w; w.x = cvt_pk_bf16(v0, v1); w.y = cvt_pk_bf16(v2, v3); w.z = cvt_pk_bf16(v4, v5); w.w = cvt_pk_bf16(v6, v7);
                     *(u32x4*)(XB + off) = w;
                     s += (v0 * v0 + v1 * v1) + (v2 * v2 + v3 * v3) + (v4 * v4 + v5 * v5) + (v6 * v6 + v7 * v7); }
-                s += __shfl_xor(s, 16); s += __shfl_xor(s, 32);
-                if (fq == 0 && do_ssq) atomicAdd(ssq_next + row, (u64)(s * SSQ_SCALE)); }
+                s = xor32_add(xor16_add(s));
+                pick[ai] = (fq == m) ? s : pick[ai]; }
+        if (do_ssq) {
+#pragma unroll
+            for (int ai = 0; ai < 2; ++ai) atomicAdd(ssq_next + row0 + ai * 128 + fq * 16, (u64)(pick[ai] * SSQ_SCALE)); }
     }
 };
 
@@ -415,7 +435,7 @@
     LAS unsigned char* lds; int tid, lane, wave, vcu, G, gw, NGW; unsigned char* ws;
 };
 __device__ __forceinline__ Frame mkframe(unsigned char* ws, LAS unsigned char* lds, int wave_s) {
-    Frame F; int tid = (wave_s << 6) | (int)__builtin_amdgcn_mbcnt_hi(~0u, __builtin_amdgcn_mbcnt_lo(~0u, 0u)); asm volatile("" : "+v"(tid)); int bx = blockIdx.x, G = gridDim.x; asm volatile("" : "+s"(bx), "+s"(G));
+    Frame F; int tid; asm volatile("v_mbcnt_lo_u32_b32 %0, -1, 0\n\tv_mbcnt_hi_u32_b32 %0, -1, %0" : "=v"(tid)); tid |= wave_s << 6; int bx = blockIdx.x, G = gridDim.x; asm volatile("" : "+s"(bx), "+s"(G));
     F.lds = lds; F.tid = tid; F.lane = tid & 63; F.wave = __builtin_amdgcn_readfirstlane(tid >> 6);
     F.G = G; F.vcu = (G % 8 == 0) ? (bx % 8) * (G / 8) + bx / 8 : bx;
     F.gw = F.vcu * 8 + F.wave; F.NGW = G * 8; F.ws = ws; return F;
@@ -423,17 +443,23 @@
 #define MFMA16(a, b, c) __builtin_amdgcn_mfma_f32_16x16x32_bf16((a), (b), (c), 0, 0, 0)
 
 constexpr int P0_SCR = 64 * 65 * 4;
-__device__ __forceinline__ void p0_transpose64(const float* W, int K, int N, const float* gk, bf16_t* WT, int kb, int n0src, int rowdst, LAS float* scr, int lane) {
-    const int k0 = 64 * kb, c4 = lane & 15, rsub = lane >> 4;
-#pragma unroll 8
-    for (int i = 0; i < 16; ++i) { const int kk = 4 * i + rsub; f32x4 v = *(const f32x4*)(W + (size_t)(k0 + kk) * N + n0src + 4 * c4); if (gk) v = v * gk[k0 + kk];
+struct TItem { const float* W; const float* gk; bf16_t* WT; int K, N, k0, n0src, rowdst; };
+__device__ __forceinline__ void t_load(const TItem& d, int lane, f32x4 (&vv)[16]) {
+    const int c4 = lane & 15, rsub = lane >> 4;
+#pragma unroll
+    for (int i = 0; i < 16; ++i) vv[i] = *(const f32x4*)(d.W + (size_t)(d.k0 + 4 * i + rsub) * d.N + d.n0src + 4 * c4);
+}
+__device__ __forceinline__ void t_finish(const TItem& d, const f32x4 (&vv)[16], LAS float* scr, int lane) {
+    const int c4 = lane & 15, rsub = lane >> 4;
+#pragma unroll
+    for (int i = 0; i < 16; ++i) { const int kk = 4 * i + rsub; f32x4 v = vv[i]; if (d.gk) v = v * d.gk[d.k0 + kk];
         scr[(4 * c4 + 0) * 65 + kk] = v[0]; scr[(4 * c4 + 1) * 65 + kk] = v[1]; scr[(4 * c4 + 2) * 65 + kk] = v[2]; scr[(4 * c4 + 3) * 65 + kk] = v[3]; }
     asm volatile("s_waitcnt lgkmcnt(0)" ::: "memory");
     const int ck = lane & 7;
 #pragma unroll
     for (int j = 0; j < 8; ++j) { const int n = 8 * j + (lane >> 3); const LAS float* s = scr + n * 65 + 8 * ck;
         u32x4 o; o.x = cvt_pk_bf16(s[0], s[1]); o.y = cvt_pk_bf16(s[2], s[3]); o.z = cvt_pk_bf16(s[4], s[5]); o.w = cvt_pk_bf16(s[6], s[7]);
-        *(u32x4*)(WT + (size_t)(rowdst + n) * K + k0 + 8 * ck) = o; }
+        *(u32x4*)(d.WT + (size_t)(d.rowdst + n) * d.K + d.k0 + 8 * ck) = o; }
     asm volatile("s_waitcnt lgkmcnt(0)" ::: "memory");
 }
 __device__ __forceinline__ void win_map(int s, int& isB, int& row) {
@@ -452,54 +478,70 @@
     const float *w_glu = a.in[11], *w_s = a.in[15], *w_pool = a.in[17], *w_out = a.in[19];
     unsigned char* ws = F.ws;
     LAS float* scr = (LAS float*)(F.lds + F.wave * P0_SCR);
-    constexpr int I_IN = 32 * 72, I_Q = 32 * 16, I_OUT = 32 * 32, I_GLU = 8 * 8, I_L = I_IN + I_Q + I_OUT + I_GLU, I_ALL = 2 * I_L;
-    for (int it = F.gw; it < I_ALL; it += F.NGW) {
-        int r = it; const int l = r / I_L; r -= l * I_L;
-        if (r < I_Q) {
-            const int kb = r >> 4, nb = r & 15, dq = 32 * nb, g = dq >> 7, k0 = 64 * kb, cc = F.lane & 15, qq = F.lane >> 4, row = 2048 + dq;
-            bf16_t* WT = (bf16_t*)(ws + WS_WA) + (size_t)l * WA_ROWS * DM;
-            f32x4 accq[4][2];
-#pragma unroll
-            for (int mt = 0; mt < 4; ++mt) { accq[mt][0] = (f32x4){0.f, 0.f, 0.f, 0.f}; accq[mt][1] = (f32x4){0.f, 0.f, 0.f, 0.f}; }
-#pragma unroll
-            for (int ks = 0; ks < 4; ++ks) {
-                bf16x8 bq[2];
-#pragma unroll
-                for (int nt = 0; nt < 2; ++nt) { const float* wp = w_pool + (((size_t)l * 4 + g) * 128 + 32 * ks + 8 * qq) * 128 + (dq & 127) + 16 * nt + cc; u32x4 p;
-                    p.x = pk_bf16_c(wp[0], wp[128]); p.y = pk_bf16_c(wp[256], wp[384]); p.z = pk_bf16_c(wp[512], wp[640]); p.w = pk_bf16_c(wp[768], wp[896]); bq[nt] = __builtin_bit_cast(bf16x8, p); }
-#pragma unroll
-                for (int mt = 0; mt < 4; ++mt) { const int k = k0 + 16 * mt + cc; const float gs = norm_g[l * DM + k];
-                    const f32x4* ap = (const f32x4*)(w_in + ((size_t)l * DM + k) * INC + 2560 + 128 * g + 32 * ks + 8 * qq); const f32x4 a0 = ap[0] * gs, a1 = ap[1] * gs; u32x4 p;
-                    p.x = pk_bf16_c(a0[0], a0[1]); p.y = pk_bf16_c(a0[2], a0[3]); p.z = pk_bf16_c(a1[0], a1[1]); p.w = pk_bf16_c(a1[2], a1[3]); const bf16x8 aq = __builtin_bit_cast(bf16x8, p);
-                    accq[mt][0] = MFMA16(aq, bq[0], accq[mt][0]); accq[mt][1] = MFMA16(aq, bq[1], accq[mt][1]); } }
-#pragma unroll
-            for (int mt = 0; mt < 4; ++mt)
-#pragma unroll
-                for (int nt = 0; nt < 2; ++nt) { u32x2 o; o.x = cvt_pk_bf16(accq[mt][nt][0], accq[mt][nt][1]); o.y = cvt_pk_bf16(accq[mt][nt][2], accq[mt][nt][3]);
-                    *(u32x2*)(WT + (size_t)(row + 16 * nt + cc) * DM + k0 + 16 * mt + 4 * qq) = o; }
-            continue; }
-        r -= I_Q;
-        if (r < I_IN) { const int kb = r / 72, j = r % 72, sb = 64 * (j < 40 ? j : j + 8); int isB, row; win_map(sb, isB, row);
-            bf16_t* dst = isB ? (bf16_t*)(ws + WS_WB) + (size_t)l * WB_ROWS * DM : (bf16_t*)(ws + WS_WA) + (size_t)l * WA_ROWS * DM;
-            p0_transpose64(w_in + (size_t)l * DM * INC, DM, INC, norm_g + l * DM, dst, kb, sb, row, scr, F.lane); continue; }
-        r -= I_IN;
-        if (r < I_OUT) { const int kb = r >> 5, nb = r & 31;
-            p0_transpose64(w_out + (size_t)l * DM * DM, DM, DM, nullptr, (bf16_t*)(ws + WS_WOUT) + (size_t)l * DM * DM, kb, 64 * nb, 64 * nb, scr, F.lane); continue; }
-        r -= I_OUT;
-        { const int kb = r >> 3, nb = r & 7;
-            p0_transpose64(w_glu + (size_t)l * 512 * 512, 512, 512, nullptr, (bf16_t*)(ws + WS_WGLU) + (size_t)l * 512 * 512, kb, 64 * nb, 64 * nb, scr, F.lane); }
+    constexpr int I_IN = 32 * 72, I_Q = 32 * 16, I_OUT = 32 * 32, I_GLU = 8 * 8, I_T = I_IN + I_OUT + I_GLU;
+    for (int it = F.gw; it < 2 * I_Q; it += F.NGW) {
+        const int l = it / I_Q, r = it - l * I_Q;
+        const int kb = r >> 4, nb = r & 15, dq = 32 * nb, g = dq >> 7, k0 = 64 * kb, cc = F.lane & 15, qq = F.lane >> 4, row = 2048 + dq;
+        bf16_t* WT = (bf16_t*)(ws + WS_WA) + (size_t)l * WA_ROWS * DM;
+        f32x4 accq[4][2];
+#pragma unroll
+        for (int mt = 0; mt < 4; ++mt) { accq[mt][0] = (f32x4){0.f, 0.f, 0.f, 0.f}; accq[mt][1] = (f32x4){0.f, 0.f, 0.f, 0.f}; }
+#pragma unroll
+        for (int ks = 0; ks < 4; ++ks) {
+            bf16x8 bq[2];
+#pragma unroll
+            for (int nt = 0; nt < 2; ++nt) { const float* wp = w_pool + (((size_t)l * 4 + g) * 128 + 32 * ks + 8 * qq) * 128 + (dq & 127) + 16 * nt + cc; u32x4 p;
+                p.x = pk_bf16_c(wp[0], wp[128]); p.y = pk_bf16_c(wp[256], wp[384]); p.z = pk_bf16_c(wp[512], wp[640]); p.w = pk_bf16_c(wp[768], wp[896]); bq[nt] = __builtin_bit_cast(bf16x8, p); }
+#pragma unroll
+            for (int mt = 0; mt < 4; ++mt) { const int k = k0 + 16 * mt + cc; const float gs = norm_g[l * DM + k];
+                const f32x4* ap = (const f32x4*)(w_in + ((size_t)l * DM + k) * INC + 2560 + 128 * g + 32 * ks + 8 * qq); const f32x4 a0 = ap[0] * gs, a1 = ap[1] * gs; u32x4 p;
+                p.x = pk_bf16_c(a0[0], a0[1]); p.y = pk_bf16_c(a0[2], a0[3]); p.z = pk_bf16_c(a1[0], a1[1]); p.w = pk_bf16_c(a1[2], a1[3]); const bf16x8 aq = __builtin_bit_cast(bf16x8, p);
+                accq[mt][0] = MFMA16(aq, bq[0], accq[mt][0]); accq[mt][1] = MFMA16(aq, bq[1], accq[mt][1]); } }
+#pragma unroll
+        for (int mt = 0; mt < 4; ++mt)
+#pragma unroll
+            for (int nt = 0; nt < 2; ++nt) { u32x2 o; o.x = pk_bf16_c(accq[mt][nt][0], accq[mt][nt][1]); o.y = pk_bf16_c(accq[mt][nt][2], accq[mt][nt][3]);
+                *(u32x2*)(WT + (size_t)(row + 16 * nt + cc) * DM + k0 + 16 * mt + 4 * qq) = o; }
+    }
+    {
+#define T_DECODE(t_, d_) do { int r_ = (t_); const int l_ = r_ / I_T; r_ -= l_ * I_T; \
+        if (r_ < I_IN) { const int kb_ = r_ / 72, j_ = r_ % 72, sb_ = 64 * (j_ < 40 ? j_ : j_ + 8); int isB_, row_; win_map(sb_, isB_, row_); \
+            d_.W = w_in + (size_t)l_ * DM * INC; d_.gk = norm_g + l_ * DM; d_.WT = isB_ ? (bf16_t*)(ws + WS_WB) + (size_t)l_ * WB_ROWS * DM : (bf16_t*)(ws + WS_WA) + (size_t)l_ * WA_ROWS * DM; \
+            d_.K = DM; d_.N = INC; d_.k0 = 64 * kb_; d_.n0src = sb_; d_.rowdst = row_; } \
+        else if (r_ < I_IN + I_OUT) { r_ -= I_IN; d_.W = w_out + (size_t)l_ * DM * DM; d_.gk = nullptr; d_.WT = (bf16_t*)(ws + WS_WOUT) + (size_t)l_ * DM * DM; d_.K = DM; d_.N = DM; d_.k0 = 64 * (r_ >> 5); d_.n0src = 64 * (r_ & 31); d_.rowdst = d_.n0src; } \
+        else { r_ -= I_IN + I_OUT; d_.W = w_glu + (size_t)l_ * 512 * 512; d_.gk = nullptr; d_.WT = (bf16_t*)(ws + WS_WGLU) + (size_t)l_ * 512 * 512; d_.K = 512; d_.N = 512; d_.k0 = 64 * (r_ >> 3); d_.n0src = 64 * (r_ & 7); d_.rowdst = d_.n0src; } } while (0)
+        constexpr int NT = 2 * I_T;
+        int t = (F.gw + F.NGW / 2) % F.NGW; TItem dA, dB; f32x4 vA[16], vB[16];
+        bool hasA = t < NT; if (hasA) { T_DECODE(t, dA); t_load(dA, F.lane, vA); }
+        while (hasA) {
+            const int t2 = t + F.NGW; const bool hasB = t2 < NT; if (hasB) { T_DECODE(t2, dB); t_load(dB, F.lane, vB); }
+            t_finish(dA, vA, scr, F.lane);
+            if (!hasB) break;
+            const int t3 = t2 + F.NGW; hasA = t3 < NT; if (hasA) { T_DECODE(t3, dA); t_load(dA, F.lane, vA); }
+            t_finish(dB, vB, scr, F.lane);
+            t = t3;
+        }
+#undef T_DECODE
     }
     { bf16_t* XB = (bf16_t*)(ws + WS_XB); u64* ssq0 = (u64*)(ws + WS_SSQ);
-      for (int m = F.gw; m < MTOK; m += F.NGW) {
-          const f32x4* xr = (const f32x4*)(x + (size_t)m * DM) + F.lane; u32x2* o = (u32x2*)(XB + (size_t)m * DM) + F.lane; float s = 0.f;
-#pragma unroll
-          for (int j = 0; j < 8; ++j) { const f32x4 v = xr[64 * j]; s += (v[0] * v[0] + v[1] * v[1]) + (v[2] * v[2] + v[3] * v[3]);
-              u32x2 w; w.x = cvt_pk_bf16(v[0], v[1]); w.y = cvt_pk_bf16(v[2], v[3]); o[64 * j] = w; }
-          s = wave_sum(s);
-          if (F.lane == 0) ssq0[m] = (u64)(s * SSQ_SCALE);
+      for (int m2 = F.gw; m2 < MTOK / 2; m2 += F.NGW) {
+          f32x4 v[2][4][2];
+#pragma unroll
+          for (int rr = 0; rr < 2; ++rr) { const f32x4* xr = (const f32x4*)(x + (size_t)(2 * m2 + rr) * DM) + 2 * F.lane;
+#pragma unroll
+              for (int j = 0; j < 4; ++j) { v[rr][j][0] = xr[128 * j]; v[rr][j][1] = xr[128 * j + 1]; } }
+#pragma unroll
+          for (int rr = 0; rr < 2; ++rr) { u32x4* o = (u32x4*)(XB + (size_t)(2 * m2 + rr) * DM) + F.lane; float s = 0.f;
+#pragma unroll
+              for (int j = 0; j < 4; ++j) { const f32x4 a = v[rr][j][0], b = v[rr][j][1];
+                  s += (a[0] * a[0] + a[1] * a[1]) + (a[2] * a[2] + a[3] * a[3]) + (b[0] * b[0] + b[1] * b[1]) + (b[2] * b[2] + b[3] * b[3]);
+                  u32x4 w; w.x = cvt_pk_bf16(a[0], a[1]); w.y = cvt_pk_bf16(a[2], a[3]); w.z = cvt_pk_bf16(b[0], b[1]); w.w = cvt_pk_bf16(b[2], b[3]); o[64 * j] = w; }
+              s = wave_sum(s);
+              if (F.lane == 0) ssq0[2 * m2 + rr] = (u64)(s * SSQ_SCALE); }
       } }
     const int gt = F.vcu * NTHR + F.tid, NGT = F.G * NTHR;
-    { u64* ssq = (u64*)(ws + WS_SSQ) + MTOK; for (int i = gt; i < 2 * MTOK; i += NGT) ssq[i] = 0ull; }
+    { u64* ssq = (u64*)(ws + WS_SSQ) + MTOK; for (int i = gt; i < 2 * MTOK; i += NGT) ssq[i] = 0ull;
+      u64* lns = (u64*)(ws + WS_LNS); for (int i = gt; i < 2 * MTOK * 2; i += NGT) lns[i] = 0ull; }
     { float* PAR = (float*)(ws + WS_PAR);
       for (int i = gt; i < PAR_N; i += NGT) { float v;
           if (i < PAR_LNG) v = a.in[12][i - PAR_BGLU]; else if (i < PAR_LNB) v = a.in[13][i - PAR_LNG]; else if (i < PAR_BS) v = a.in[14][i - PAR_LNB];
@@ -596,75 +638,67 @@
     const bf16_t* WSG = (const bf16_t*)(F.ws + WS_WSG) + (size_t)layer * 8 * 128 * 128;
     const float* PAR = (const float*)(F.ws + WS_PAR);
     const float* ln_g = PAR + PAR_LNG + layer * SGUW; const float* ln_b = PAR + PAR_LNB + layer * SGUW; const float* b_s = PAR + PAR_BS + layer * 1024;
-    LAS float* red = (LAS float*)F.lds;
-    LAS float* stat = (LAS float*)(F.lds + 32768);
-    LAS unsigned char* tiles = F.lds + 36864;
+    const long long* lns = (const long long*)(F.ws + WS_LNS) + (size_t)layer * MTOK * 2;
+    LAS unsigned char* tiles = F.lds;
     const int o = F.tid & 15, r0 = F.tid >> 4, c = F.lane & 15, q = F.lane >> 4, w = F.wave;
     for (int ch = F.vcu; ch < MTOK / 128; ch += F.G) {
         const bf16_t* gp = GVT + (size_t)r0 * MTOK + ch * 128 + 8 * o;
-        { float s[8], qq[8];
-#pragma unroll
-          for (int j = 0; j < 8; ++j) { s[j] = 0.f; qq[j] = 0.f; }
-#pragma unroll 8
-          for (int i = 0; i < 32; ++i) { const u32x4 v = *(const u32x4*)(gp + (size_t)(32 * i) * MTOK);
-              const float e0 = bf_lo(v.x), e1 = bf_hi(v.x), e2 = bf_lo(v.y), e3 = bf_hi(v.y), e4 = bf_lo(v.z), e5 = bf_hi(v.z), e6 = bf_lo(v.w), e7 = bf_hi(v.w);
-              s[0] += e0; qq[0] += e0 * e0; s[1] += e1; qq[1] += e1 * e1; s[2] += e2; qq[2] += e2 * e2; s[3] += e3; qq[3] += e3 * e3;
-              s[4] += e4; qq[4] += e4 * e4; s[5] += e5; qq[5] += e5 * e5; s[6] += e6; qq[6] += e6 * e6; s[7] += e7; qq[7] += e7 * e7; }
-#pragma unroll
-          for (int j = 0; j < 8; ++j) { red[(r0 * 128 + 8 * o + j) * 2] = s[j]; red[(r0 * 128 + 8 * o + j) * 2 + 1] = qq[j]; } }
-        __syncthreads();
-        if (F.tid < 128) { float ss = 0.f, q2 = 0.f;
-            for (int r = 0; r < 32; ++r) { ss += red[(r * 128 + F.tid) * 2]; q2 += red[(r * 128 + F.tid) * 2 + 1]; }
-            const float mean = ss * (1.0f / 1024.0f), var = fmaxf(q2 * (1.0f / 1024.0f) - mean * mean, 0.f);
-            stat[F.tid * 2] = mean; stat[F.tid * 2 + 1] = rsqrtf(var + LN_EPS); }
-        __syncthreads();
         float mu[8], rs[8];
 #pragma unroll
-        for (int j = 0; j < 8; ++j) { mu[j] = stat[(8 * o + j) * 2]; rs[j] = stat[(8 * o + j) * 2 + 1]; }
-        u32x4 stg[4]; bf16x8 wnx[4];
-#pragma unroll
-        for (int i = 0; i < 4; ++i) stg[i] = *(const u32x4*)(gp + (size_t)(32 * i) * MTOK);
-        { const int t0n = 16 * (w & 7);
-#pragma unroll
-          for (int ks = 0; ks < 4; ++ks) wnx[ks] = *(const bf16x8*)(WSG + ((size_t)0 * 128 + t0n + c) * 128 + 8 * q + 32 * ks); }
+        for (int j = 0; j < 8; ++j) { const long long* sp = lns + (size_t)(ch * 128 + 8 * o + j) * 2; const float mean = (float)sp[0] * (1.0f / (LNS_SCALE * 1024.0f)), ex2 = (float)sp[1] * (1.0f / (LNS_SCALE * 1024.0f));
+            mu[j] = mean; rs[j] = rsqrtf(fmaxf(ex2 - mean * mean, 0.f) + LN_EPS); }
+        u32x4 stg[2][4]; bf16x8 wcur[2][4];
+#pragma unroll
+        for (int hh = 0; hh < 2; ++hh) { const int t0n = 16 * ((w + hh) & 7);
+#pragma unroll
+            for (int i = 0; i < 4; ++i) stg[hh][i] = *(const u32x4*)(gp + (size_t)(hh * 128 + 32 * i) * MTOK);
+#pragma unroll
+            for (int ks = 0; ks < 4; ++ks) wcur[hh][ks] = *(const bf16x8*)(WSG + ((size_t)hh * 128 + t0n + c) * 128 + 8 * q + 32 * ks); }
 #pragma unroll 1
-        for (int h = 0; h < 8; ++h) {
-            LAS unsigned char* tile = tiles + (h & 1) * SGU_TILE;
-#pragma unroll
-            for (int i = 0; i < 4; ++i) { const int d = r0 + 32 * i, chn = h * 128 + d, rho = 16 * ((d >> 2) & 7) + 4 * (d >> 5) + (d & 3); const float g = ln_g[chn], b = ln_b[chn]; u32x4 wv;
-                wv.x = cvt_pk_bf16((bf_lo(stg[i].x) - mu[0]) * rs[0] * g + b, (bf_hi(stg[i].x) - mu[1]) * rs[1] * g + b);
-                wv.y = cvt_pk_bf16((bf_lo(stg[i].y) - mu[2]) * rs[2] * g + b, (bf_hi(stg[i].y) - mu[3]) * rs[3] * g + b);
-                wv.z = cvt_pk_bf16((bf_lo(stg[i].z) - mu[4]) * rs[4] * g + b, (bf_hi(stg[i].z) - mu[5]) * rs[5] * g + b);
-                wv.w = cvt_pk_bf16((bf_lo(stg[i].w) - mu[6]) * rs[6] * g + b, (bf_hi(stg[i].w) - mu[7]) * rs[7] * g + b);
-                *(LAS u32x4*)(tile + rho * SGU_ROWB + 16 * o) = wv; }
-            const int tt = (w + h) & 7, t0 = 16 * tt, nks = (tt >> 1) + 1;
-            const int m = ch * 128 + t0 + c;
-            bf16x8 wcur[4];
-#pragma unroll
-            for (int ks = 0; ks < 4; ++ks) wcur[ks] = wnx[ks];
-            u32x4 ugv[4];
-#pragma unroll
-            for (int j = 0; j < 4; ++j) ugv[j] = *(const u32x4*)(UG + (size_t)m * 1024 + h * 128 + 32 * q + 8 * j);
-            if (h < 7) { const int t0n = 16 * ((w + h + 1) & 7);
-#pragma unroll
-                for (int i = 0; i < 4; ++i) stg[i] = *(const u32x4*)(gp + (size_t)((h + 1) * 128 + 32 * i) * MTOK);
-#pragma unroll
-                for (int ks = 0; ks < 4; ++ks) wnx[ks] = *(const bf16x8*)(WSG + ((size_t)(h + 1) * 128 + t0n + c) * 128 + 8 * q + 32 * ks); }
+        for (int hp = 0; hp < 4; ++hp) {
+#pragma unroll
+            for (int hh = 0; hh < 2; ++hh) { LAS unsigned char* tile = tiles + ((hp & 1) * 2 + hh) * SGU_TILE; const int h = 2 * hp + hh;
+#pragma unroll
+                for (int i = 0; i < 4; ++i) { const int d = r0 + 32 * i, chn = h * 128 + d, rho = 16 * (2 * (d >> 5) + ((d >> 2) & 1)) + 4 * ((d >> 3) & 3) + (d & 3); const float g = ln_g[chn], b = ln_b[chn]; const u32x4 sv = stg[hh][i]; u32x4 wv;
+                    wv.x = cvt_pk_bf16((bf_lo(sv.x) - mu[0]) * rs[0] * g + b, (bf_hi(sv.x) - mu[1]) * rs[1] * g + b);
+                    wv.y = cvt_pk_bf16((bf_lo(sv.y) - mu[2]) * rs[2] * g + b, (bf_hi(sv.y) - mu[3]) * rs[3] * g + b);
+                    wv.z = cvt_pk_bf16((bf_lo(sv.z) - mu[4]) * rs[4] * g + b, (bf_hi(sv.z) - mu[5]) * rs[5] * g + b);
+                    wv.w = cvt_pk_bf16((bf_lo(sv.w) - mu[6]) * rs[6] * g + b, (bf_hi(sv.w) - mu[7]) * rs[7] * g + b);
+                    *(LAS u32x4*)(tile + rho * SGU_ROWB + 16 * o) = wv; } }
+            u32x4 ugv[2][4];
+#pragma unroll
+            for (int hh = 0; hh < 2; ++hh) { const int h = 2 * hp + hh, m = ch * 128 + 16 * ((w + h) & 7) + c;
+#pragma unroll
+                for (int j = 0; j < 4; ++j) ugv[hh][j] = *(const u32x4*)(UG + (size_t)m * 1024 + h * 128 + 32 * j + 8 * q); }
+            if (hp < 3) {
+#pragma unroll
+                for (int hh = 0; hh < 2; ++hh) { const int h = 2 * (hp + 1) + hh;
+#pragma unroll
+                    for (int i = 0; i < 4; ++i) stg[hh][i] = *(const u32x4*)(gp + (size_t)(h * 128 + 32 * i) * MTOK); } }
             __syncthreads();
-            f32x4 acc[8];
-#pragma unroll
-            for (int r = 0; r < 8; ++r) acc[r] = (f32x4){0.f, 0.f, 0.f, 0.f};
-            const LAS unsigned char* ab = tile + c * SGU_ROWB + 16 * q;
-#pragma unroll
-            for (int ks = 0; ks < 4; ++ks) { if (ks < nks) {
-#pragma unroll
-                for (int r = 0; r < 8; ++r) { const bf16x8 av = *(const LAS bf16x8*)(ab + (16 * r) * SGU_ROWB + 64 * ks); acc[r] = MFMA16(av, wcur[ks], acc[r]); } } }
-            const float bs = b_s[h * 128 + t0 + c];
-#pragma unroll
-            for (int j = 0; j < 4; ++j) { const int col = h * 128 + 32 * q + 8 * j; const u32x4 ug = ugv[j]; u32x4 wv;
-                wv.x = cvt_pk_bf16((acc[2 * j][0] + bs) * bf_lo(ug.x), (acc[2 * j][1] + bs) * bf_hi(ug.x)); wv.y = cvt_pk_bf16((acc[2 * j][2] + bs) * bf_lo(ug.y), (acc[2 * j][3] + bs) * bf_hi(ug.y));
-                wv.z = cvt_pk_bf16((acc[2 * j + 1][0] + bs) * bf_lo(ug.z), (acc[2 * j + 1][1] + bs) * bf_hi(ug.z)); wv.w = cvt_pk_bf16((acc[2 * j + 1][2] + bs) * bf_lo(ug.w), (acc[2 * j + 1][3] + bs) * bf_hi(ug.w));
-                *(u32x4*)(Y + (size_t)m * DM + 512 + col) = wv; }
+            f32x4 acc[2][8];
+#pragma unroll
+            for (int hh = 0; hh < 2; ++hh) { const int h = 2 * hp + hh, tt = (w + h) & 7, nks = (tt >> 1) + 1;
+                const LAS unsigned char* ab = tiles + ((hp & 1) * 2 + hh) * SGU_TILE + c * SGU_ROWB + 16 * q;
+#pragma unroll
+                for (int r = 0; r < 8; ++r) acc[hh][r] = (f32x4){0.f, 0.f, 0.f, 0.f};
+#pragma unroll
+                for (int ks = 0; ks < 4; ++ks) { if (ks < nks) {
+#pragma unroll
+                    for (int r = 0; r < 8; ++r) { const bf16x8 av = *(const LAS bf16x8*)(ab + (16 * r) * SGU_ROWB + 64 * ks); acc[hh][r] = MFMA16(av, wcur[hh][ks], acc[hh][r]); } } } }
+            if (hp < 3) {
+#pragma unroll
+                for (int hh = 0; hh < 2; ++hh) { const int h = 2 * (hp + 1) + hh, t0n = 16 * ((w + h) & 7);
+#pragma unroll
+                    for (int ks = 0; ks < 4; ++ks) wcur[hh][ks] = *(const bf16x8*)(WSG + ((size_t)h * 128 + t0n + c) * 128 + 8 * q + 32 * ks); } }
+#pragma unroll
+            for (int hh = 0; hh < 2; ++hh) { const int h = 2 * hp + hh, t0 = 16 * ((w + h) & 7), m = ch * 128 + t0 + c;
+                const float bs = b_s[h * 128 + t0 + c];
+#pragma unroll
+                for (int j = 0; j < 4; ++j) { const int col = h * 128 + 32 * j + 8 * q; const u32x4 ug = ugv[hh][j]; u32x4 wv;
+                    wv.x = cvt_pk_bf16((acc[hh][2 * j][0] + bs) * bf_lo(ug.x), (acc[hh][2 * j][1] + bs) * bf_hi(ug.x)); wv.y = cvt_pk_bf16((acc[hh][2 * j][2] + bs) * bf_lo(ug.y), (acc[hh][2 * j][3] + bs) * bf_hi(ug.y));
+                    wv.z = cvt_pk_bf16((acc[hh][2 * j + 1][0] + bs) * bf_lo(ug.z), (acc[hh][2 * j + 1][1] + bs) * bf_hi(ug.z)); wv.w = cvt_pk_bf16((acc[hh][2 * j + 1][2] + bs) * bf_lo(ug.w), (acc[hh][2 * j + 1][3] + bs) * bf_hi(ug.w));
+                    *(u32x4*)(Y + (size_t)m * DM + 512 + col) = wv; } }
         }
         __syncthreads();
     }
@@ -846,15 +880,19 @@
             if (sub == 0) { const Frame F = mkframe(ws, lds, wave_s); p0_prologue(F, args); }
             else if (sub == 1) {
                 if (l == 0 && rep == 0) { const Frame F = mkframe(ws, lds, wave_s); s5_tables_a(F, args); }
+                const int rbase = (gx % 8 == 0 && gx == 256) ? 4096 * (bx & 7) : -1;
+                LAS float* rtab = (LAS float*)(lds + RING_BYTES);
+                { const Frame F = mkframe(ws, lds, wave_s); const u64* ssq = (const u64*)(ws + WS_SSQ) + (size_t)l * MTOK;
+                  if (rbase >= 0) { for (int i = F.tid; i < 4096; i += NTHR) rtab[i] = rsqrtf((float)ssq[rbase + i] * (1.0f / (SSQ_SCALE * (float)DM)) + RMS_EPS); }
+                  __syncthreads(); }
                 SchedIn S{gx, bx, l, (const char*)ws};
-                EpiIn E{ws, l};
+                EpiIn E{ws, l, rtab, rbase};
                 pg8::gemm_phase<EpiIn, SchedIn, true, true>(lds, wave_s, DM, DM, DM, S, E);
             } else if (sub == 2) {
-                const Frame F = mkframe(ws, lds, wave_s);
-                if (l == 0 && rep == 0) s5_tables_b(F);
-                if (PROBE_SUB == 0 || PROBE_SUB == 1 || rep == 0) m1_sgu(F, l);
-                if (PROBE_SUB == 0 || PROBE_SUB == 2 || rep == 0) m1_send(F, l);
-                if (PROBE_SUB == 0 || PROBE_SUB == 3 || rep == 0) p2_pool(F, l);
+                if (l == 0 && rep == 0) { const Frame F = mkframe(ws, lds, wave_s); s5_tables_b(F); }
+                if (PROBE_SUB == 0 || PROBE_SUB == 1 || rep == 0) { const Frame F = mkframe(ws, lds, wave_s); m1_sgu(F, l); }
+                if (PROBE_SUB == 0 || PROBE_SUB == 2 || rep == 0) { const Frame F = mkframe(ws, lds, wave_s); m1_send(F, l); }
+                if (PROBE_SUB == 0 || PROBE_SUB == 3 || rep == 0) { const Frame F = mkframe(ws, lds, wave_s); p2_pool(F, l); }
             } else if (sub == 3) { const Frame F = mkframe(ws, lds, wave_s); m3_s5(F, l); }
             else if (sub == 4) {
                 SchedMix S{gx, bx, l, (const char*)ws};
```

Measured after the change: 2.233 ms. 3.0% less time.
